# Performance work log

Measured on AMD Instinct MI355X. Metric: run time of the kernel, lower is better.

## Reference

```python
"""One inference step of a hybrid diffusion / flow-matching backbone: DEPTH trunk layers, shared weights.

Each layer: adaLN-modulated RMSNorm -> one combined input projection feeding three parallel mixers
(A: bidirectional RG-LRU with centred width-4 depthwise conv, B: windowed GQA with per-head sink and
2-D axial rotary on latent tokens, C: multi-scale pooling mixer) -> per-branch projection to D_MODEL,
per-channel sigmoid-gated merge, one output projection, gated residual -> adaLN-modulated RMSNorm ->
gated MLP with width-3 depthwise conv before the GELU (ConvGLU) -> gated residual. Final RMSNorm.

Group (i) context pass: x_prompt (BATCH, SEQ, D_MODEL), modulated by c_ctx (D_MODEL,);
  context tokens read only context tokens.
Group (ii) denoising step: x_sample (DEC_BATCH, DEC_SEQ, D_MODEL) latent grid tokens, modulated by
  c (DEC_BATCH, D_MODEL), reading cached per-layer context tensors:
  cache_k   (DEC_BATCH, DEPTH, PAST_LEN, N_KV_HEADS, HEAD_DIM)  context keys (no rotary)
  cache_v   (DEC_BATCH, DEPTH, PAST_LEN, N_KV_HEADS, HEAD_DIM)  context values
  state_lru (DEC_BATCH, DEPTH, 2, D_RNN)  final context RG-LRU state per direction (0 fwd, 1 bwd)
Returns (y_prompt, y_sample, new_cache_k, new_cache_v, new_state_lru):
  y_prompt (BATCH, SEQ, D_MODEL), y_sample (DEC_BATCH, DEC_SEQ, D_MODEL),
  new_cache_k, new_cache_v (BATCH, DEPTH, SEQ, N_KV_HEADS, HEAD_DIM), new_state_lru (BATCH, DEPTH, 2, D_RNN)
"""
import jax, jax.numpy as jnp
from jax import lax

D_MODEL = 1024
BATCH = 32
SEQ = 256
DEPTH = 2
DEC_BATCH = 2
DEC_SEQ = 2048
PAST_LEN = 512

GRID_W = 64
EPS = 1e-6
N_BRANCH = 3
D_RNN = 1024
LRU_HEADS = 8
LRU_BLOCK = D_RNN // LRU_HEADS
LRU_CONV_W = 4
LRU_C = 8.0
N_HEADS = 8
N_KV_HEADS = 2
KV_GROUPS = N_HEADS // N_KV_HEADS
HEAD_DIM = 128
D_ATTN = N_HEADS * HEAD_DIM
D_KV = N_KV_HEADS * HEAD_DIM
WINDOW = 128
BLOCK_Q = 128
ROPE_BASE = 10000.0
NEG_INF = -1e30
D_POOL = 1024
POOL_WINDOWS = (2, 4, 8, 16)
POOL_GROUP = D_POOL // len(POOL_WINDOWS)
D_IN = D_RNN + D_ATTN + 2 * D_KV + D_POOL + N_BRANCH * D_MODEL
D_FF = 2816
FFN_CONV_W = 3


def rmsnorm(x, g):
    xf = x.astype(jnp.float32)
    xf = xf * lax.rsqrt(jnp.mean(xf * xf, axis=-1, keepdims=True) + EPS)
    return xf.astype(x.dtype) * g


def dwconv(x, w, b, pad_left):
    T = x.shape[1]
    width = w.shape[0]
    xp = jnp.pad(x, ((0, 0), (pad_left, width - 1 - pad_left), (0, 0)))
    y = xp[:, 0:T] * w[0]
    for k in range(1, width):
        y = y + xp[:, k:k + T] * w[k]
    return y + b


def linear_scan(a, b, h0):
    b = b.at[:, 0].add(a[:, 0] * h0)

    def combine(left, right):
        a_l, b_l = left
        a_r, b_r = right
        return a_l * a_r, a_r * b_l + b_r

    _, h = lax.associative_scan(combine, (a, b), axis=1)
    return h


def rglru_direction(x, wa, ba, wx, bx, lam, h0):
    B, T, _ = x.shape
    xb = x.reshape(B, T, LRU_HEADS, LRU_BLOCK)
    r = jax.nn.sigmoid(jnp.einsum('bthi,hij->bthj', xb, wa).reshape(B, T, D_RNN) + ba)
    i = jax.nn.sigmoid(jnp.einsum('bthi,hij->bthj', xb, wx).reshape(B, T, D_RNN) + bx)
    log_a = -LRU_C * r * jax.nn.softplus(-lam)
    a = jnp.exp(log_a)
    b = jnp.sqrt(-jnp.expm1(2.0 * log_a)) * (i * x)
    return linear_scan(a, b, h0)


def rglru_bidir(x, p, h0):
    xf = x.astype(jnp.float32)
    h0 = h0.astype(jnp.float32)
    hf = rglru_direction(xf, p['lru_wa'][0], p['lru_ba'][0], p['lru_wx'][0], p['lru_bx'][0],
                         p['lru_lambda'][0], h0[:, 0])
    hb = jnp.flip(rglru_direction(jnp.flip(xf, 1), p['lru_wa'][1], p['lru_ba'][1], p['lru_wx'][1],
                                  p['lru_bx'][1], p['lru_lambda'][1], h0[:, 1]), 1)
    final = jnp.stack([hf[:, -1], hb[:, 0]], axis=1)
    return (hf + hb).astype(x.dtype), final.astype(x.dtype)


def rope_half(x, pos):
    nf = x.shape[-1] // 2
    freqs = ROPE_BASE ** (-jnp.arange(nf, dtype=jnp.float32) / nf)
    ang = pos.astype(jnp.float32)[:, None] * freqs[None, :]
    cos = jnp.cos(ang)[None, :, None, :]
    sin = jnp.sin(ang)[None, :, None, :]
    xf = x.astype(jnp.float32)
    x1, x2 = xf[..., :nf], xf[..., nf:]
    return jnp.concatenate([x1 * cos - x2 * sin, x1 * sin + x2 * cos], axis=-1)


def axial_rope(x):
    T = x.shape[1]
    rows = T // GRID_W
    row, col = jnp.meshgrid(jnp.arange(rows), jnp.arange(GRID_W), indexing='ij')
    half = x.shape[-1] // 2
    out = jnp.concatenate([rope_half(x[..., :half], row.reshape(-1)),
                           rope_half(x[..., half:], col.reshape(-1))], axis=-1)
    return out.astype(x.dtype)


def sink_logits(sink, B):
    return jnp.broadcast_to(sink.astype(jnp.float32).reshape(1, N_KV_HEADS, KV_GROUPS, 1, 1),
                            (B, N_KV_HEADS, KV_GROUPS, BLOCK_Q, 1))


def attn_context(q, k, v, sink):
    B, S = q.shape[:2]
    scale = HEAD_DIM ** -0.5
    sink_b = sink_logits(sink, B)

    def block(j):
        qj = lax.dynamic_slice_in_dim(q, j * BLOCK_Q, BLOCK_Q, axis=1)
        qj = qj.reshape(B, BLOCK_Q, N_KV_HEADS, KV_GROUPS, HEAD_DIM)
        s = jnp.einsum('bqkgd,bckd->bkgqc', qj, k).astype(jnp.float32) * scale
        pr = jax.nn.softmax(jnp.concatenate([s, sink_b], axis=-1), axis=-1)[..., :S]
        o = jnp.einsum('bkgqc,bckd->bqkgd', pr.astype(v.dtype), v)
        return o.reshape(B, BLOCK_Q, D_ATTN)

    out = lax.map(block, jnp.arange(S // BLOCK_Q))
    return jnp.transpose(out, (1, 0, 2, 3)).reshape(B, S, D_ATTN)


def attn_latent(q, k, v, kc, vc, sink):
    B, T = q.shape[:2]
    Lc = kc.shape[1]
    span = BLOCK_Q + 2 * WINDOW
    scale = HEAD_DIM ** -0.5
    kp = jnp.pad(k, ((0, 0), (WINDOW, WINDOW), (0, 0), (0, 0)))
    vp = jnp.pad(v, ((0, 0), (WINDOW, WINDOW), (0, 0), (0, 0)))
    sink_b = sink_logits(sink, B)

    def block(j):
        start = j * BLOCK_Q
        qj = lax.dynamic_slice_in_dim(q, start, BLOCK_Q, axis=1)
        qj = qj.reshape(B, BLOCK_Q, N_KV_HEADS, KV_GROUPS, HEAD_DIM)
        kj = lax.dynamic_slice_in_dim(kp, start, span, axis=1)
        vj = lax.dynamic_slice_in_dim(vp, start, span, axis=1)
        qpos = start + jnp.arange(BLOCK_Q)
        kpos = start - WINDOW + jnp.arange(span)
        valid = ((jnp.abs(qpos[:, None] - kpos[None, :]) <= WINDOW)
                 & (kpos >= 0)[None, :] & (kpos < T)[None, :])
        s_w = jnp.einsum('bqkgd,bwkd->bkgqw', qj, kj).astype(jnp.float32) * scale
        s_w = jnp.where(valid, s_w, NEG_INF)
        s_c = jnp.einsum('bqkgd,bckd->bkgqc', qj, kc).astype(jnp.float32) * scale
        pr = jax.nn.softmax(jnp.concatenate([s_w, s_c, sink_b], axis=-1), axis=-1)
        o = (jnp.einsum('bkgqw,bwkd->bqkgd', pr[..., :span].astype(vj.dtype), vj)
             + jnp.einsum('bkgqc,bckd->bqkgd', pr[..., span:span + Lc].astype(vc.dtype), vc))
        return o.reshape(B, BLOCK_Q, D_ATTN)

    out = lax.map(block, jnp.arange(T // BLOCK_Q))
    return jnp.transpose(out, (1, 0, 2, 3)).reshape(B, T, D_ATTN)


def multiscale_pool(x, w, scale):
    B, T, _ = x.shape
    xf = x.astype(jnp.float32)
    csum = jnp.concatenate([jnp.zeros((B, 1, D_POOL), jnp.float32), jnp.cumsum(xf, axis=1)], axis=1)
    t = jnp.arange(T)
    parts = []
    for gi, win in enumerate(POOL_WINDOWS):
        c0, c1 = gi * POOL_GROUP, (gi + 1) * POOL_GROUP
        lo = jnp.clip(t - win // 2, 0, T)
        hi = jnp.clip(t + win // 2, 0, T)
        cnt = (hi - lo).astype(jnp.float32)[None, :, None]
        mean = (csum[:, hi, c0:c1] - csum[:, lo, c0:c1]) / cnt
        parts.append(mean - xf[..., c0:c1])
    pooled = jnp.stack(parts, axis=2).astype(x.dtype)
    y = jnp.einsum('btgi,gij->btgj', pooled, w).reshape(B, T, D_POOL)
    return y * scale


def trunk_layer(x, mod, p, ctx_k, ctx_v, ctx_h):
    latent = ctx_k is not None
    B, T, _ = x.shape
    shift1, scale1, gate1, shift2, scale2, gate2 = jnp.split(mod, 6, axis=-1)
    h = rmsnorm(x, p['norm1']) * (1.0 + scale1) + shift1
    proj = h @ p['w_in']
    s0 = D_RNN
    s1 = s0 + D_ATTN
    s2 = s1 + D_KV
    s3 = s2 + D_KV
    s4 = s3 + D_POOL
    xa, q, k, v, xc, g = (proj[..., :s0], proj[..., s0:s1], proj[..., s1:s2],
                          proj[..., s2:s3], proj[..., s3:s4], proj[..., s4:])
    xa = dwconv(xa, p['lru_conv'], p['lru_conv_b'], LRU_CONV_W // 2)
    h0 = ctx_h if latent else jnp.zeros((B, 2, D_RNN), x.dtype)
    ya, h_final = rglru_bidir(xa, p, h0)
    q = q.reshape(B, T, N_HEADS, HEAD_DIM)
    k = k.reshape(B, T, N_KV_HEADS, HEAD_DIM)
    v = v.reshape(B, T, N_KV_HEADS, HEAD_DIM)
    if latent:
        yb = attn_latent(axial_rope(q), axial_rope(k), v, ctx_k, ctx_v, p['attn_sink'])
    else:
        yb = attn_context(q, k, v, p['attn_sink'])
    yc = multiscale_pool(xc, p['pool_w'], p['pool_scale'])
    gates = jax.nn.sigmoid(g + p['b_gate']).reshape(B, T, N_BRANCH, D_MODEL)
    merged = (gates[:, :, 0] * (ya @ p['w_branch'][0])
              + gates[:, :, 1] * (yb @ p['w_branch'][1])
              + gates[:, :, 2] * (yc @ p['w_branch'][2]))
    x = x + gate1 * (merged @ p['w_out'])
    h2 = rmsnorm(x, p['norm2']) * (1.0 + scale2) + shift2
    up = h2 @ p['ffn_up']
    gff = dwconv(up[..., :D_FF], p['ffn_conv'], p['ffn_conv_b'], FFN_CONV_W // 2)
    x = x + gate2 * ((jax.nn.gelu(gff) * up[..., D_FF:]) @ p['ffn_down'])
    return x, k, v, h_final


def setup_inputs(seed: int = 0) -> dict:
    key = jax.random.key(seed)
    ks = iter(jax.random.split(key, 32))

    def nrm(shape, s):
        return jax.random.normal(next(ks), shape, jnp.float32) * s

    u = jax.random.uniform(next(ks), (DEPTH, 2, D_RNN), jnp.float32, minval=0.9, maxval=0.999)
    a0 = u ** (1.0 / LRU_C)
    lru_lambda = jnp.log(a0) - jnp.log1p(-a0)
    return {
        'x_prompt': nrm((BATCH, SEQ, D_MODEL), 1.0),
        'x_sample': nrm((DEC_BATCH, DEC_SEQ, D_MODEL), 1.0),
        'cache_k': nrm((DEC_BATCH, DEPTH, PAST_LEN, N_KV_HEADS, HEAD_DIM), 1.0),
        'cache_v': nrm((DEC_BATCH, DEPTH, PAST_LEN, N_KV_HEADS, HEAD_DIM), 1.0),
        'state_lru': nrm((DEC_BATCH, DEPTH, 2, D_RNN), 0.5),
        'c': nrm((DEC_BATCH, D_MODEL), 1.0),
        'c_ctx': nrm((D_MODEL,), 1.0),
        'w_ada': nrm((DEPTH, D_MODEL, 6 * D_MODEL), 0.5 * D_MODEL ** -0.5),
        'b_ada': nrm((DEPTH, 6 * D_MODEL), 0.02),
        'norm1': 1.0 + nrm((DEPTH, D_MODEL), 0.05),
        'norm2': 1.0 + nrm((DEPTH, D_MODEL), 0.05),
        'w_in': nrm((DEPTH, D_MODEL, D_IN), D_MODEL ** -0.5),
        'b_gate': nrm((DEPTH, N_BRANCH * D_MODEL), 0.1),
        'lru_conv': nrm((DEPTH, LRU_CONV_W, D_RNN), LRU_CONV_W ** -0.5),
        'lru_conv_b': nrm((DEPTH, D_RNN), 0.02),
        'lru_wa': nrm((DEPTH, 2, LRU_HEADS, LRU_BLOCK, LRU_BLOCK), LRU_BLOCK ** -0.5),
        'lru_ba': nrm((DEPTH, 2, D_RNN), 0.1),
        'lru_wx': nrm((DEPTH, 2, LRU_HEADS, LRU_BLOCK, LRU_BLOCK), LRU_BLOCK ** -0.5),
        'lru_bx': nrm((DEPTH, 2, D_RNN), 0.1),
        'lru_lambda': lru_lambda,
        'attn_sink': nrm((DEPTH, N_HEADS), 0.5),
        'pool_w': nrm((DEPTH, len(POOL_WINDOWS), POOL_GROUP, POOL_GROUP), POOL_GROUP ** -0.5),
        'pool_scale': 1.0 + nrm((DEPTH, D_POOL), 0.05),
        'w_branch': nrm((DEPTH, N_BRANCH, D_MODEL, D_MODEL), D_MODEL ** -0.5),
        'w_out': nrm((DEPTH, D_MODEL, D_MODEL), D_MODEL ** -0.5),
        'ffn_up': nrm((DEPTH, D_MODEL, 2 * D_FF), D_MODEL ** -0.5),
        'ffn_conv': nrm((DEPTH, FFN_CONV_W, D_FF), FFN_CONV_W ** -0.5),
        'ffn_conv_b': nrm((DEPTH, D_FF), 0.02),
        'ffn_down': nrm((DEPTH, D_FF, D_MODEL), D_FF ** -0.5),
        'final_norm': 1.0 + nrm((D_MODEL,), 0.05),
    }


def reference(x_prompt, x_sample, cache_k, cache_v, state_lru, c, c_ctx, w_ada, b_ada, norm1, norm2,
              w_in, b_gate, lru_conv, lru_conv_b, lru_wa, lru_ba, lru_wx, lru_bx, lru_lambda, attn_sink,
              pool_w, pool_scale, w_branch, w_out, ffn_up, ffn_conv, ffn_conv_b, ffn_down, final_norm):
    xp = x_prompt
    xs = x_sample
    ks, vs, hs = [], [], []
    for l in range(DEPTH):
        p = {
            'norm1': norm1[l], 'norm2': norm2[l], 'w_in': w_in[l], 'b_gate': b_gate[l],
            'lru_conv': lru_conv[l], 'lru_conv_b': lru_conv_b[l], 'lru_wa': lru_wa[l], 'lru_ba': lru_ba[l],
            'lru_wx': lru_wx[l], 'lru_bx': lru_bx[l], 'lru_lambda': lru_lambda[l], 'attn_sink': attn_sink[l],
            'pool_w': pool_w[l], 'pool_scale': pool_scale[l], 'w_branch': w_branch[l], 'w_out': w_out[l],
            'ffn_up': ffn_up[l], 'ffn_conv': ffn_conv[l], 'ffn_conv_b': ffn_conv_b[l], 'ffn_down': ffn_down[l],
        }
        mod_ctx = jax.nn.silu(c_ctx) @ w_ada[l] + b_ada[l]
        mod_lat = (jax.nn.silu(c) @ w_ada[l] + b_ada[l])[:, None, :]
        xp, k_l, v_l, h_l = trunk_layer(xp, mod_ctx, p, None, None, None)
        xs, _, _, _ = trunk_layer(xs, mod_lat, p, cache_k[:, l], cache_v[:, l], state_lru[:, l])
        ks.append(k_l)
        vs.append(v_l)
        hs.append(h_l)
    y_prompt = rmsnorm(xp, final_norm)
    y_sample = rmsnorm(xs, final_norm)
    new_cache_k = jnp.stack(ks, axis=1)
    new_cache_v = jnp.stack(vs, axis=1)
    new_state_lru = jnp.stack(hs, axis=1)
    return (y_prompt, y_sample, new_cache_k, new_cache_v, new_state_lru)
```

## Files before the change

kernel.hip:

```cpp
#include <hip/hip_runtime.h>
#include <hip/hip_cooperative_groups.h>
#include <cstdio>
namespace cg = cooperative_groups;

#define LAS __attribute__((address_space(3)))
typedef unsigned short bf16_t;
typedef short bf16x8 __attribute__((ext_vector_type(8)));
typedef float f32x4 __attribute__((ext_vector_type(4)));
typedef unsigned u32x4 __attribute__((ext_vector_type(4)));
typedef unsigned u32x2 __attribute__((ext_vector_type(2)));
typedef short bf16x4 __attribute__((ext_vector_type(4)));

constexpr int MROWS = 12288, MCTX = 8192;
constexpr size_t S24 = (size_t)MROWS * 1024 * 2;
constexpr size_t OFF_WIN = 0;
constexpr size_t OFF_WBR = OFF_WIN + (size_t)6656 * 1024 * 2;
constexpr size_t OFF_WOUT = OFF_WBR + (size_t)3 * 1024 * 1024 * 2;
constexpr size_t OFF_WUP = OFF_WOUT + (size_t)1024 * 1024 * 2;
constexpr size_t OFF_WDN = OFF_WUP + (size_t)5632 * 1024 * 2;
constexpr size_t OFF_GW = OFF_WDN + (size_t)1024 * 2816 * 2;
constexpr size_t OFF_PW = OFF_GW + (size_t)2 * 8 * 256 * 128 * 2;
constexpr size_t OFF_MOD = OFF_PW + (size_t)4 * 256 * 256 * 2;
constexpr size_t OFF_CK = OFF_MOD + (size_t)2 * 3 * 6144 * 4;
constexpr size_t OFF_CV = OFF_CK + (size_t)2 * 2 * 512 * 256 * 2;
constexpr size_t OFF_ROPE = OFF_CV + (size_t)2 * 2 * 512 * 256 * 2;
constexpr size_t OFF_SUMM = OFF_ROPE + (size_t)2 * 64 * 32 * 4;
constexpr size_t OFF_BAR = OFF_SUMM + (size_t)2 * 2 * 16 * 1024 * 2 * 4;
constexpr size_t OFF_ACT0 = OFF_BAR + 16384;
constexpr size_t OFF_XAQ = OFF_ACT0;
constexpr size_t OFF_XC = OFF_XAQ + 2 * S24;
constexpr size_t OFF_KB = OFF_XC + S24;
constexpr size_t OFF_VB = OFF_KB + (size_t)MROWS * 256 * 2;
constexpr size_t OFF_GT = OFF_VB + (size_t)MROWS * 256 * 2;
constexpr size_t OFF_YB = OFF_GT + S24;
constexpr size_t OFF_PL = OFF_YB + S24;
constexpr size_t OFF_YA = OFF_PL + S24;
constexpr size_t OFF_H = OFF_YA + S24;
constexpr size_t OFF_END = OFF_H + S24;
constexpr size_t OFF_U = OFF_XAQ;
constexpr size_t OFF_ACT = OFF_PL;
constexpr size_t OUT_K = (size_t)MROWS * 1024;
constexpr size_t OUT_V = OUT_K + (size_t)32 * 2 * 256 * 256;
constexpr size_t OUT_H = OUT_V + (size_t)32 * 2 * 256 * 256;

struct Params {
    const float *x_prompt, *x_sample, *cache_k, *cache_v, *state_lru, *c, *c_ctx, *w_ada, *b_ada, *norm1, *norm2,
        *w_in, *b_gate, *lru_conv, *lru_conv_b, *lru_wa, *lru_ba, *lru_wx, *lru_bx, *lru_lambda, *attn_sink,
        *pool_w, *pool_scale, *w_branch, *w_out, *ffn_up, *ffn_conv, *ffn_conv_b, *ffn_down, *final_norm;
    float* out; unsigned char* ws;
};

__device__ __forceinline__ unsigned short f2bf(float f) { unsigned u = __float_as_uint(f); u += 0x7FFFu + ((u >> 16) & 1u); return (unsigned short)(u >> 16); }
__device__ __forceinline__ float bf2f(unsigned short b) { return __uint_as_float(((unsigned)b) << 16); }
__device__ __forceinline__ unsigned pack2(float a, float b) { return (unsigned)f2bf(a) | ((unsigned)f2bf(b) << 16); }
__device__ __forceinline__ int otid() { int t = threadIdx.x; asm volatile("" : "+v"(t)); return t; }
__device__ __forceinline__ float sigmoidf_(float x) { return __builtin_amdgcn_rcpf(1.0f + __expf(-x)); }

constexpr int HTB = 128 * 64 * 2;
__device__ __forceinline__ int lds_byte(int r, int c) { const int st = (r >> 4) * 2 + (c >> 5), rr = r & 15, cc = c & 31, ob = rr * 64 + cc * 2; return st * 1024 + (ob ^ (((ob >> 9) & 1) << 5)); }
__device__ __forceinline__ void stage_rc(int b, int& R, int& C) { const int st = b / 1024, sb = b % 1024, swz = sb ^ (((sb >> 9) & 1) << 5); R = (st >> 1) * 16 + swz / 64; C = (st & 1) * 32 + (swz % 64) / 2; }

struct Unit { const char* a; const char* b; int pm, pn, z; };
struct Sched {
    const char* A; const char* B; int lda, ldb, acol, nM, nN, G, c;
    __device__ __forceinline__ bool next(int i, Unit& u) const {
        const long L = (long)i * G + c; const int nwg = nM * nN; if (L >= nwg) return false;
        int wgid = (int)L; { const int q = nwg / 8, r = nwg % 8, xcd = wgid % 8, off = wgid / 8; wgid = (xcd < r ? xcd * (q + 1) : r * (q + 1) + (xcd - r) * q) + off; }
        const int nig = 8 * nN, gid = wgid / nig, fm = gid * 8, gsz = (nM - fm) < 8 ? (nM - fm) : 8;
        u.pm = fm + ((wgid % nig) % gsz); u.pn = (wgid % nig) / gsz;
        u.a = A + ((size_t)u.pm * 256 * lda + (size_t)u.pn * acol) * 2; u.b = B + (size_t)u.pn * 256 * ldb * 2; u.z = 0; return true;
    }
};
struct MergeSched {
    const char* ws; int lda, ldb, c;
    __device__ __forceinline__ bool next(int i, Unit& u) const {
        if (c >= 192 || i >= 6) return false;
        const int nwg = 192, nN = 4, nM = 48;
        int wgid = c; { const int q = nwg / 8, xcd = wgid % 8, off = wgid / 8; wgid = xcd * q + off; }
        const int nig = 8 * nN, gid = wgid / nig, fm = gid * 8, gsz = (nM - fm) < 8 ? (nM - fm) : 8;
        u.pm = fm + ((wgid % nig) % gsz); u.pn = (wgid % nig) / gsz; u.z = i;
        const int j = i >> 1;
        const size_t aoff = (size_t)u.pm * 256 * 1024 * 2;
        size_t ao = OFF_H, bo = OFF_WIN + (size_t)3584 * 1024 * 2;
        if (i & 1) { bo = OFF_WBR; ao = OFF_YA; if (j == 1) ao = OFF_YB; if (j == 2) ao = OFF_XC; }
        u.a = ws + ao + aoff; u.b = ws + bo + ((size_t)j * 1024 + (size_t)u.pn * 256) * 1024 * 2;
        return true;
    }
};

template <class Epi, class SchedT>
__device__ __forceinline__ void gemm_phase(LAS unsigned char* lds, const SchedT& S, const int K_, const Epi& E) {
    int K = K_; asm volatile("" : "+s"(K));
    int tid_ = threadIdx.x; asm volatile("" : "+v"(tid_));
    const int tid = tid_, wid = __builtin_amdgcn_readfirstlane(tid >> 6), lane = tid & 63, wr = wid >> 2, wc = wid & 3, fr = lane & 15, fq = lane >> 4;
    const int nt = K / 64;
    unsigned voffA[2], voffB[2];
#pragma unroll
    for (int i = 0; i < 2; ++i) { int R, C; stage_rc(tid * 16 + i * 8192, R, C); voffA[i] = (unsigned)(R * S.lda + C) * 2u; voffB[i] = (unsigned)(R * S.ldb + C) * 2u; }
    const size_t kstep = 128;
    const size_t hstepA = (size_t)128 * S.lda * 2, hstepB = (size_t)128 * S.ldb * 2;
    const unsigned ldsw = (unsigned)wid * 1024u;
    const int aoff = lds_byte(wr * 64 + fr, fq * 8), boff = lds_byte(wc * 32 + fr, fq * 8);
#define G_SA(b, h) (((b) * 2 + (h)) * HTB)
#define G_SB(b, h) ((4 + (b) * 2 + (h)) * HTB)
#define G_STAGE(bufoff, gbase, voff) do { _Pragma("unroll") for (int _i = 0; _i < 2; ++_i) \
        __builtin_amdgcn_global_load_lds((const unsigned*)((const char*)(gbase) + (voff)[_i]), (LAS unsigned*)(lds + (bufoff) + ldsw + _i * 8192), 16, 0, 0); } while (0)
#define G_LDA(dst, b, h) do { _Pragma("unroll") for (int m = 0; m < 4; ++m) _Pragma("unroll") for (int k = 0; k < 2; ++k) dst[m][k] = *(const LAS bf16x8*)(lds + G_SA(b, h) + aoff + m * 2048 + k * 1024); } while (0)
#define G_LDB(dst, b, h) do { _Pragma("unroll") for (int n = 0; n < 2; ++n) _Pragma("unroll") for (int k = 0; k < 2; ++k) dst[n][k] = *(const LAS bf16x8*)(lds + G_SB(b, h) + boff + n * 2048 + k * 1024); } while (0)
#define G_MMA(ai, bj, At, Bt) do { __builtin_amdgcn_s_setprio(1); _Pragma("unroll") for (int m = 0; m < 4; ++m) _Pragma("unroll") for (int n = 0; n < 2; ++n) _Pragma("unroll") for (int k = 0; k < 2; ++k) \
        acc[ai][bj][m][n] = __builtin_amdgcn_mfma_f32_16x16x32_bf16(Bt[n][k], At[m][k], acc[ai][bj][m][n], 0, 0, 0); __builtin_amdgcn_s_setprio(0); } while (0)
#define G_WAIT_V(n) asm volatile("s_waitcnt vmcnt(" #n ")" ::: "memory")
#define G_WAIT_L(n) asm volatile("s_waitcnt lgkmcnt(" #n ")" ::: "memory")
#define G_BAR __builtin_amdgcn_s_barrier()
#define G_SCHED __builtin_amdgcn_sched_barrier(0)
    Unit cur, nxt; int ui = 0;
    if (!S.next(0, cur)) return;
    f32x4 acc[2][2][4][2];
#pragma unroll
    for (int a = 0; a < 2; ++a)
#pragma unroll
        for (int b = 0; b < 2; ++b)
#pragma unroll
            for (int m = 0; m < 4; ++m)
#pragma unroll
                for (int n = 0; n < 2; ++n) acc[a][b][m][n] = (f32x4){0.f, 0.f, 0.f, 0.f};
    bf16x8 At[4][2], B0[2][2], B1[2][2];
    const char* cA = cur.a; const char* cB = cur.b;
    G_STAGE(G_SB(0, 0), cB, voffB); G_STAGE(G_SA(0, 0), cA, voffA); G_STAGE(G_SB(0, 1), cB + hstepB, voffB); G_STAGE(G_SA(0, 1), cA + hstepA, voffA);
    if (wr == 1) G_BAR;
    G_WAIT_V(4); G_BAR;
    G_STAGE(G_SB(1, 0), cB + kstep, voffB); G_STAGE(G_SA(1, 0), cA + kstep, voffA); G_STAGE(G_SB(1, 1), cB + hstepB + kstep, voffB);
    G_WAIT_V(6); G_BAR;
    for (;;) {
        const bool has_next = S.next(ui + 1, nxt);
        const char* nA = has_next ? nxt.a : cA; const char* nB = has_next ? nxt.b : cB;
        for (int t = 0; t < nt; t += 2) {
            const bool last = (t == nt - 2);
            const char* a1 = cA + (size_t)(t + 1) * kstep;
            const char* a2 = last ? nA : cA + (size_t)(t + 2) * kstep; const char* b2 = last ? nB : cB + (size_t)(t + 2) * kstep;
            const char* a3 = a2 + kstep; const char* b3 = b2 + kstep;
            G_LDB(B0, 0, 0); G_SCHED; G_LDA(At, 0, 0); G_STAGE(G_SA(1, 1), a1 + hstepA, voffA);
            G_WAIT_L(8); G_BAR; G_WAIT_L(0); G_MMA(0, 0, At, B0); G_BAR; G_SCHED;
            G_LDB(B1, 0, 1); G_STAGE(G_SB(0, 0), b2, voffB);
            G_BAR; G_WAIT_L(0); G_MMA(0, 1, At, B1); G_BAR;
            G_LDA(At, 0, 1); G_STAGE(G_SA(0, 0), a2, voffA);
            G_BAR; G_WAIT_L(0); G_MMA(1, 0, At, B0); G_BAR; G_SCHED;
            G_STAGE(G_SB(0, 1), b2 + hstepB, voffB);
            G_WAIT_V(6); G_BAR; G_MMA(1, 1, At, B1); G_BAR;
            G_LDB(B0, 1, 0); G_SCHED; G_LDA(At, 1, 0); G_STAGE(G_SA(0, 1), a2 + hstepA, voffA);
            G_WAIT_L(8); G_BAR; G_WAIT_L(0); G_MMA(0, 0, At, B0); G_BAR; G_SCHED;
            G_LDB(B1, 1, 1); G_STAGE(G_SB(1, 0), b3, voffB);
            G_BAR; G_WAIT_L(0); G_MMA(0, 1, At, B1); G_BAR;
            G_LDA(At, 1, 1); G_STAGE(G_SA(1, 0), a3, voffA);
            G_BAR; G_WAIT_L(0); G_MMA(1, 0, At, B0); G_BAR; G_SCHED;
            G_STAGE(G_SB(1, 1), b3 + hstepB, voffB);
            G_WAIT_V(6); G_BAR; G_MMA(1, 1, At, B1); G_BAR;
        }
        E(acc, cur, wr, wc, fr, fq);
        if (!has_next) break;
#pragma unroll
        for (int a = 0; a < 2; ++a)
#pragma unroll
            for (int b = 0; b < 2; ++b)
#pragma unroll
                for (int m = 0; m < 4; ++m)
#pragma unroll
                    for (int n = 0; n < 2; ++n) acc[a][b][m][n] = (f32x4){0.f, 0.f, 0.f, 0.f};
        cur = nxt; cA = nA; cB = nB; ++ui;
    }
    G_WAIT_V(0);
    if (wr == 0) G_BAR;
    G_BAR;
#undef G_SA
#undef G_SB
#undef G_STAGE
#undef G_LDA
#undef G_LDB
#undef G_MMA
#undef G_WAIT_V
#undef G_WAIT_L
#undef G_BAR
#undef G_SCHED
}

#define EPI_LOOP_BEGIN \
    _Pragma("unroll") for (int ai = 0; ai < 2; ++ai) _Pragma("unroll") for (int m = 0; m < 4; ++m) { const int row = u.pm * 256 + wr * 64 + fr + ai * 128 + m * 16; \
    _Pragma("unroll") for (int bj = 0; bj < 2; ++bj) _Pragma("unroll") for (int n = 0; n < 2; ++n) { const int cl = wc * 32 + 4 * fq + bj * 128 + n * 16; const f32x4 v = acc[ai][bj][m][n];
#define EPI_LOOP_END } }

__device__ __forceinline__ int seq_group(int row) { return row < MCTX ? 0 : 1 + ((row - MCTX) >> 11); }

struct EpiIn {
    bf16_t* xaq; bf16_t* xc; bf16_t* kb; bf16_t* vb; float* outk; float* outv; const float* rc; int l;
    __device__ __forceinline__ void operator()(const f32x4 (&acc)[2][2][4][2], const Unit& u, int wr, int wc, int fr, int fq) const {
        const int pn = u.pn; const bool qk = pn >= 4 && pn <= 8;
        bf16_t* dst; int ld, cbase; float* fo = nullptr;
        if (pn < 4) { dst = xaq; ld = 1024; cbase = pn * 256; }
        else if (pn < 8) { dst = xaq + (size_t)MROWS * 1024; ld = 1024; cbase = pn * 256 - 1024; }
        else if (pn == 8) { dst = kb; ld = 256; cbase = 0; fo = outk; }
        else if (pn == 9) { dst = vb; ld = 256; cbase = 0; fo = outv; }
        else { dst = xc; ld = 1024; cbase = pn * 256 - 2560; }
        const int hh = wc >> 1, i0 = 16 * (wc & 1) + 4 * fq;
        const int c1 = cbase + (qk ? 64 * hh + i0 : wc * 32 + 4 * fq), dc = qk ? 32 : 16;
        const bool rope = qk && u.pm >= 32;
#pragma unroll
        for (int ai = 0; ai < 2; ++ai) {
            f32x4 csm[4], snm[4];
#pragma unroll
            for (int m = 0; m < 4; ++m) { csm[m] = (f32x4){1.f, 1.f, 1.f, 1.f}; snm[m] = (f32x4){0.f, 0.f, 0.f, 0.f};
                if (rope) { const int row = u.pm * 256 + wr * 64 + fr + ai * 128 + m * 16; const int t = (row - MCTX) & 2047; const int pos = hh == 0 ? (t >> 6) : (t & 63);
                    csm[m] = *(const f32x4*)(rc + pos * 32 + i0); snm[m] = *(const f32x4*)(rc + 2048 + pos * 32 + i0); } }
#pragma unroll
            for (int m = 0; m < 4; ++m) {
                const int row = u.pm * 256 + wr * 64 + fr + ai * 128 + m * 16;
                const f32x4 cs = csm[m], sn = snm[m];
                bf16_t* dp = dst + (size_t)row * ld + c1;
                float* fp = fo + ((size_t)(((row >> 8) * 2 + l) * 256 + (row & 255))) * 256 + c1;
#pragma unroll
                for (int bj = 0; bj < 2; ++bj) {
                    const f32x4 x1 = acc[ai][bj][m][0], x2 = acc[ai][bj][m][1];
                    const f32x4 o1 = x1 * cs - x2 * sn, o2 = x1 * sn + x2 * cs;
                    uint2 p1, p2; p1.x = pack2(o1[0], o1[1]); p1.y = pack2(o1[2], o1[3]); p2.x = pack2(o2[0], o2[1]); p2.y = pack2(o2[2], o2[3]);
                    *(uint2*)(dp + bj * 128) = p1; *(uint2*)(dp + bj * 128 + dc) = p2;
                    if (fo != nullptr && row < MCTX) { *(f32x4*)(fp + bj * 128) = o1; *(f32x4*)(fp + bj * 128 + dc) = o2; }
                }
            }
        }
    }
};
struct EpiGate {
    bf16_t* gt; const float* bias;
    __device__ __forceinline__ void operator()(const f32x4 (&acc)[2][2][4][2], const Unit& u, int wr, int wc, int fr, int fq) const {
        const int c0 = u.pn * 256 + wc * 32 + 4 * fq;
        f32x4 bb[4];
#pragma unroll
        for (int g = 0; g < 4; ++g) bb[g] = *(const f32x4*)(bias + c0 + (g >> 1) * 128 + (g & 1) * 16);
#pragma unroll
        for (int ai = 0; ai < 2; ++ai)
#pragma unroll
            for (int m = 0; m < 4; ++m) { const int row = u.pm * 256 + wr * 64 + fr + ai * 128 + m * 16;
#pragma unroll
                for (int g = 0; g < 4; ++g) { const f32x4 v = acc[ai][g >> 1][m][g & 1];
                    uint2 pk; pk.x = pack2(sigmoidf_(v[0] + bb[g][0]), sigmoidf_(v[1] + bb[g][1])); pk.y = pack2(sigmoidf_(v[2] + bb[g][2]), sigmoidf_(v[3] + bb[g][3]));
                    *(uint2*)(gt + (size_t)row * 1024 + c0 + (g >> 1) * 128 + (g & 1) * 16) = pk; } }
    }
};
template <int j> struct EpiBranch {
    const bf16_t* gt; float* tmp; bf16_t* mg;
    __device__ __forceinline__ void operator()(const f32x4 (&acc)[2][2][4][2], const Unit& u, int wr, int wc, int fr, int fq) const {
        const int c0 = u.pn * 256 + wc * 32 + 4 * fq;
#pragma unroll
        for (int ai = 0; ai < 2; ++ai)
#pragma unroll
            for (int m = 0; m < 4; ++m) {
                const unsigned ro = (unsigned)(u.pm * 256 + wr * 64 + fr + ai * 128 + m * 16) * 1024u + (unsigned)c0;
                uint2 gp[4]; f32x4 tv[4];
#pragma unroll
                for (int g = 0; g < 4; ++g) { const unsigned o = ro + (g >> 1) * 128 + (g & 1) * 16;
                    gp[g] = *(const uint2*)(gt + o); tv[g] = (f32x4){0.f, 0.f, 0.f, 0.f}; if (j != 0) tv[g] = *(const f32x4*)(tmp + o); }
#pragma unroll
                for (int g = 0; g < 4; ++g) { const unsigned o = ro + (g >> 1) * 128 + (g & 1) * 16;
                    const f32x4 v = acc[ai][g >> 1][m][g & 1];
                    f32x4 r = tv[g];
                    r[0] += v[0] * bf2f((unsigned short)(gp[g].x & 0xffff)); r[1] += v[1] * bf2f((unsigned short)(gp[g].x >> 16));
                    r[2] += v[2] * bf2f((unsigned short)(gp[g].y & 0xffff)); r[3] += v[3] * bf2f((unsigned short)(gp[g].y >> 16));
                    if (j != 2) *(f32x4*)(tmp + o) = r;
                    else { uint2 pk; pk.x = pack2(r[0], r[1]); pk.y = pack2(r[2], r[3]); *(uint2*)(mg + o) = pk; } }
            }
    }
};
struct EpiMerge {
    bf16_t* gt; const float* bgate; float* tmp; bf16_t* mg;
    __device__ __forceinline__ void operator()(const f32x4 (&acc)[2][2][4][2], const Unit& u, int wr, int wc, int fr, int fq) const {
        const int j = u.z >> 1;
        if ((u.z & 1) == 0) { EpiGate E{gt, bgate + j * 1024}; E(acc, u, wr, wc, fr, fq); }
        else if (j == 0) { EpiBranch<0> E{gt, tmp, mg}; E(acc, u, wr, wc, fr, fq); }
        else if (j == 1) { EpiBranch<1> E{gt, tmp, mg}; E(acc, u, wr, wc, fr, fq); }
        else { EpiBranch<2> E{gt, tmp, mg}; E(acc, u, wr, wc, fr, fq); }
    }
};
struct EpiRes {
    float* x; const float* mod; int goff;
    __device__ __forceinline__ void operator()(const f32x4 (&acc)[2][2][4][2], const Unit& u, int wr, int wc, int fr, int fq) const {
        const float* gsrc = mod + seq_group(u.pm * 256) * 6144 + goff;
        const int c0 = u.pn * 256 + wc * 32 + 4 * fq;
        f32x4 gg[4];
#pragma unroll
        for (int g = 0; g < 4; ++g) gg[g] = *(const f32x4*)(gsrc + c0 + (g >> 1) * 128 + (g & 1) * 16);
#pragma unroll
        for (int ai = 0; ai < 2; ++ai)
#pragma unroll
            for (int mp = 0; mp < 2; ++mp) {
                f32x4 xv[8];
#pragma unroll
                for (int k = 0; k < 8; ++k) { const int m = mp * 2 + (k >> 2), g = k & 3; xv[k] = *(const f32x4*)(x + ((unsigned)(u.pm * 256 + wr * 64 + fr + ai * 128 + m * 16) * 1024u + (unsigned)(c0 + (g >> 1) * 128 + (g & 1) * 16))); }
#pragma unroll
                for (int k = 0; k < 8; ++k) { const int m = mp * 2 + (k >> 2), g = k & 3; *(f32x4*)(x + ((unsigned)(u.pm * 256 + wr * 64 + fr + ai * 128 + m * 16) * 1024u + (unsigned)(c0 + (g >> 1) * 128 + (g & 1) * 16))) = xv[k] + gg[g] * acc[ai][g >> 1][m][g & 1]; }
            }
    }
};
struct EpiBf {
    bf16_t* dst; int ld;
    __device__ __forceinline__ void operator()(const f32x4 (&acc)[2][2][4][2], const Unit& u, int wr, int wc, int fr, int fq) const {
        EPI_LOOP_BEGIN
            const int col = u.pn * 256 + cl;
            uint2 pk; pk.x = pack2(v[0], v[1]); pk.y = pack2(v[2], v[3]);
            *(uint2*)(dst + (size_t)row * ld + col) = pk;
        EPI_LOOP_END
    }
};
struct EpiPool {
    bf16_t* dst; const float* scale;
    __device__ __forceinline__ void operator()(const f32x4 (&acc)[2][2][4][2], const Unit& u, int wr, int wc, int fr, int fq) const {
        const int c0 = u.pn * 256 + wc * 32 + 4 * fq;
        f32x4 sc[4];
#pragma unroll
        for (int g = 0; g < 4; ++g) sc[g] = *(const f32x4*)(scale + c0 + (g >> 1) * 128 + (g & 1) * 16);
#pragma unroll
        for (int ai = 0; ai < 2; ++ai)
#pragma unroll
            for (int m = 0; m < 4; ++m) { const int row = u.pm * 256 + wr * 64 + fr + ai * 128 + m * 16;
#pragma unroll
                for (int g = 0; g < 4; ++g) { const f32x4 v = acc[ai][g >> 1][m][g & 1] * sc[g];
                    uint2 pk; pk.x = pack2(v[0], v[1]); pk.y = pack2(v[2], v[3]);
                    *(uint2*)(dst + (size_t)row * 1024 + c0 + (g >> 1) * 128 + (g & 1) * 16) = pk; } }
    }
};

struct TileDesc { const float* src; int lds_; bf16_t* dst; int ldd, k0, n0, perm; };
__device__ __forceinline__ int swap45(int p) { return (p & ~48) | ((p & 16) << 1) | ((p & 32) >> 1); }
__device__ __forceinline__ TileDesc weight_tile(const Params& P, int l, int t) {
    unsigned char* ws = P.ws; TileDesc d; int r = t; d.perm = 0;
    if (r < 1664) { d.src = P.w_in + (size_t)l * 1024 * 6656; d.lds_ = 6656; d.dst = (bf16_t*)(ws + OFF_WIN); d.ldd = 1024; d.k0 = (r / 104) * 64; d.n0 = (r % 104) * 64; d.perm = (d.n0 >= 1024 && d.n0 < 2304) ? 1 : 0; }
    else if ((r -= 1664) < 768) { const int j = r / 256; r %= 256; d.src = P.w_branch + (size_t)(l * 3 + j) * 1024 * 1024; d.lds_ = 1024; d.dst = (bf16_t*)(ws + OFF_WBR) + (size_t)j * 1024 * 1024; d.ldd = 1024; d.k0 = (r / 16) * 64; d.n0 = (r % 16) * 64; }
    else if ((r -= 768) < 128) { const int mat = r / 64; r %= 64; const int dh = r / 4; r %= 4;
        d.src = (mat ? P.lru_wx : P.lru_wa) + (size_t)(l * 16 + dh) * 128 * 128; d.lds_ = 128; d.dst = (bf16_t*)(ws + OFF_GW) + (size_t)dh * 256 * 128 + (size_t)mat * 128 * 128; d.ldd = 128; d.k0 = (r / 2) * 64; d.n0 = (r % 2) * 64; }
    else if ((r -= 128) < 64) { const int g = r / 16; r %= 16; d.src = P.pool_w + (size_t)(l * 4 + g) * 256 * 256; d.lds_ = 256; d.dst = (bf16_t*)(ws + OFF_PW) + (size_t)g * 256 * 256; d.ldd = 256; d.k0 = (r / 4) * 64; d.n0 = (r % 4) * 64; }
    else if ((r -= 64) < 256) { d.src = P.w_out + (size_t)l * 1024 * 1024; d.lds_ = 1024; d.dst = (bf16_t*)(ws + OFF_WOUT); d.ldd = 1024; d.k0 = (r / 16) * 64; d.n0 = (r % 16) * 64; }
    else if ((r -= 256) < 1408) { d.src = P.ffn_up + (size_t)l * 1024 * 5632; d.lds_ = 5632; d.dst = (bf16_t*)(ws + OFF_WUP); d.ldd = 1024; d.k0 = (r / 88) * 64; d.n0 = (r % 88) * 64; }
    else { r -= 1408; d.src = P.ffn_down + (size_t)l * 2816 * 1024; d.lds_ = 1024; d.dst = (bf16_t*)(ws + OFF_WDN); d.ldd = 2816; d.k0 = (r / 16) * 64; d.n0 = (r % 16) * 64; }
    return d;
}
__device__ void convert_weights(const Params& P, int l, LAS unsigned char* lds, int t_begin, int t_end, int first, int stride) {
    LAS bf16_t* sm = (LAS bf16_t*)lds;
    const int tid = otid();
    const int kk0 = tid >> 4, n4 = (tid & 15) * 4, nn = tid >> 3, ck = tid & 7;
    int t = t_begin + first;
    if (t >= t_end) return;
    TileDesc d = weight_tile(P, l, t);
    f32x4 v0 = *(const f32x4*)(d.src + (size_t)(d.k0 + kk0) * d.lds_ + d.n0 + n4), v1 = *(const f32x4*)(d.src + (size_t)(d.k0 + kk0 + 32) * d.lds_ + d.n0 + n4);
    for (;;) {
        __syncthreads();
#pragma unroll
        for (int e = 0; e < 4; ++e) { sm[(n4 + e) * 72 + kk0] = f2bf(v0[e]); sm[(n4 + e) * 72 + kk0 + 32] = f2bf(v1[e]); }
        __syncthreads();
        const TileDesc cur = d; const int tn = t + stride; const bool more = tn < t_end;
        if (more) { d = weight_tile(P, l, tn); v0 = *(const f32x4*)(d.src + (size_t)(d.k0 + kk0) * d.lds_ + d.n0 + n4); v1 = *(const f32x4*)(d.src + (size_t)(d.k0 + kk0 + 32) * d.lds_ + d.n0 + n4); }
        const u32x4 o = *(const LAS u32x4*)(sm + nn * 72 + ck * 8);
        const int nrow = cur.perm ? swap45(cur.n0 + nn) : (cur.n0 + nn);
        *(u32x4*)(cur.dst + (size_t)nrow * cur.ldd + cur.k0 + ck * 8) = o;
        if (!more) break;
        t = tn;
    }
    __syncthreads();
}

__device__ void phase0(const Params& P, LAS unsigned char* lds) {
    const int tid = otid(), G = gridDim.x, c = blockIdx.x;
    { const size_t n4 = (size_t)MROWS * 1024 / 4, nc4 = (size_t)MCTX * 1024 / 4;
      for (size_t i = (size_t)c * 512 + tid; i < n4; i += (size_t)G * 512) {
          const float4 v = i < nc4 ? ((const float4*)P.x_prompt)[i] : ((const float4*)P.x_sample)[i - nc4];
          ((float4*)P.out)[i] = v; } }
    { bf16_t* ck = (bf16_t*)(P.ws + OFF_CK); bf16_t* cv = (bf16_t*)(P.ws + OFF_CV);
      for (int i = c * 512 + tid; i < 2 * 2 * 512 * 256; i += G * 512) {
          const int e = i & 255, t = (i >> 8) & 511, b = (i >> 17) & 1, l = i >> 18;
          const size_t si = ((size_t)((b * 2 + l) * 512 + t)) * 256 + e;
          ck[i] = f2bf(P.cache_k[si]); cv[i] = f2bf(P.cache_v[si]); } }
    { float* rc = (float*)(P.ws + OFF_ROPE); float* rs = rc + 2048;
      for (int i = c * 512 + tid; i < 2048; i += G * 512) {
          const int pos = i >> 5, k = i & 31; const float fr = powf(10000.0f, -(float)k / 32.0f); const float ang = (float)pos * fr;
          rc[i] = cosf(ang); rs[i] = sinf(ang); } }
    { LAS float* sv = (LAS float*)lds;
      LAS float* red = sv + 3072;
      __syncthreads();
      for (int i = tid; i < 3072; i += 512) { const int s = i >> 10, k = i & 1023; const float x = s == 0 ? P.c_ctx[k] : P.c[(s - 1) * 1024 + k]; sv[i] = x / (1.0f + expf(-x)); }
      __syncthreads();
      float* mod = (float*)(P.ws + OFF_MOD);
      for (int it = c; it < 384; it += G) {
          const int l = it / 192, cg_ = it % 192, cl = tid & 31, kg = tid >> 5, col = cg_ * 32 + cl;
          const float* w = P.w_ada + (size_t)l * 1024 * 6144 + col;
          float a0 = 0.f, a1 = 0.f, a2 = 0.f;
#pragma unroll 16
          for (int k = kg * 64; k < kg * 64 + 64; ++k) { const float wv = w[(size_t)k * 6144]; a0 += sv[k] * wv; a1 += sv[1024 + k] * wv; a2 += sv[2048 + k] * wv; }
          red[(kg * 3 + 0) * 32 + cl] = a0; red[(kg * 3 + 1) * 32 + cl] = a1; red[(kg * 3 + 2) * 32 + cl] = a2;
          __syncthreads();
          if (tid < 96) { const int s = tid >> 5, cc = tid & 31; float sum = 0.f;
#pragma unroll
              for (int g = 0; g < 16; ++g) sum += red[(g * 3 + s) * 32 + cc];
              mod[(size_t)(l * 3 + s) * 6144 + cg_ * 32 + cc] = sum + P.b_ada[l * 6144 + cg_ * 32 + cc]; }
          __syncthreads();
      } }
}

__device__ void norm_phase(const float* __restrict__ X, const float* __restrict__ gw, const float* __restrict__ mod, int shift_off, int scale_off, bf16_t* __restrict__ H) {
    const int tid = otid(); const int lane = tid & 63, wv = blockIdx.x * 8 + (tid >> 6), nw = gridDim.x * 8;
    for (int row = wv; row < MROWS; row += nw) {
        const float* md = mod + seq_group(row) * 6144;
        f32x4 v[4]; float ss = 0.f;
#pragma unroll
        for (int i = 0; i < 4; ++i) { v[i] = *(const f32x4*)(X + (size_t)row * 1024 + i * 256 + lane * 4); ss += v[i][0] * v[i][0] + v[i][1] * v[i][1] + v[i][2] * v[i][2] + v[i][3] * v[i][3]; }
#pragma unroll
        for (int o = 32; o >= 1; o >>= 1) ss += __shfl_xor(ss, o);
        const float rstd = rsqrtf(ss * (1.0f / 1024.0f) + 1e-6f);
#pragma unroll
        for (int i = 0; i < 4; ++i) { const int col = i * 256 + lane * 4;
            const f32x4 g = *(const f32x4*)(gw + col), sc = *(const f32x4*)(md + scale_off + col), sh = *(const f32x4*)(md + shift_off + col);
            f32x4 h;
#pragma unroll
            for (int e = 0; e < 4; ++e) h[e] = v[i][e] * rstd * g[e] * (1.0f + sc[e]) + sh[e];
            uint2 pk; pk.x = pack2(h[0], h[1]); pk.y = pack2(h[2], h[3]);
            *(uint2*)(H + (size_t)row * 1024 + col) = pk; }
    }
}
__device__ void final_norm_phase(float* X, const float* __restrict__ gw) {
    const int tid = otid(); const int lane = tid & 63, wv = blockIdx.x * 8 + (tid >> 6), nw = gridDim.x * 8;
    for (int row = wv; row < MROWS; row += nw) {
        f32x4 v[4]; float ss = 0.f;
#pragma unroll
        for (int i = 0; i < 4; ++i) { v[i] = *(const f32x4*)(X + (size_t)row * 1024 + i * 256 + lane * 4); ss += v[i][0] * v[i][0] + v[i][1] * v[i][1] + v[i][2] * v[i][2] + v[i][3] * v[i][3]; }
#pragma unroll
        for (int o = 32; o >= 1; o >>= 1) ss += __shfl_xor(ss, o);
        const float rstd = rsqrtf(ss * (1.0f / 1024.0f) + 1e-6f);
#pragma unroll
        for (int i = 0; i < 4; ++i) { const int col = i * 256 + lane * 4; const f32x4 g = *(const f32x4*)(gw + col);
            f32x4 h;
#pragma unroll
            for (int e = 0; e < 4; ++e) h[e] = v[i][e] * rstd * g[e];
            *(f32x4*)(X + (size_t)row * 1024 + col) = h; }
    }
}

__device__ void pool_phase(const bf16_t* __restrict__ XC, bf16_t* __restrict__ PL) {
    const int tid = otid();
    for (int idx = blockIdx.x * 512 + tid; idx < (MROWS / 16) * 128; idx += gridDim.x * 512) {
        const int rs = (idx >> 7) * 16, ch = (idx & 127) * 8, g = ch >> 8, half = 1 << g;
        const int T = rs < MCTX ? 256 : 2048, row0 = rs < MCTX ? (rs & ~255) : MCTX + ((rs - MCTX) & ~2047), tl0 = rs - row0;
        const bf16_t* base = XC + (size_t)row0 * 1024 + ch;
        float s[8];
#pragma unroll
        for (int e = 0; e < 8; ++e) s[e] = 0.f;
        { const int lo = max(tl0 - half, 0), hi = min(tl0 + half, T);
          for (int t = lo; t < hi; ++t) { const bf16x8 x = *(const bf16x8*)(base + (size_t)t * 1024);
#pragma unroll
              for (int e = 0; e < 8; ++e) s[e] += bf2f((unsigned short)x[e]); } }
#pragma unroll 4
        for (int i = 0; i < 16; ++i) {
            const int t = tl0 + i;
            const int lo = max(t - half, 0), hi = min(t + half, T);
            const bf16x8 xs = *(const bf16x8*)(base + (size_t)t * 1024);
            const float inv = 1.0f / (float)(hi - lo);
            u32x4 o; o.x = pack2(s[0] * inv - bf2f((unsigned short)xs[0]), s[1] * inv - bf2f((unsigned short)xs[1])); o.y = pack2(s[2] * inv - bf2f((unsigned short)xs[2]), s[3] * inv - bf2f((unsigned short)xs[3]));
            o.z = pack2(s[4] * inv - bf2f((unsigned short)xs[4]), s[5] * inv - bf2f((unsigned short)xs[5])); o.w = pack2(s[6] * inv - bf2f((unsigned short)xs[6]), s[7] * inv - bf2f((unsigned short)xs[7]));
            *(u32x4*)(PL + (size_t)(row0 + t) * 1024 + ch) = o;
            if (t + half < T) { const bf16x8 x = *(const bf16x8*)(base + (size_t)(t + half) * 1024);
#pragma unroll
                for (int e = 0; e < 8; ++e) s[e] += bf2f((unsigned short)x[e]); }
            if (t - half >= 0) { const bf16x8 x = *(const bf16x8*)(base + (size_t)(t - half) * 1024);
#pragma unroll
                for (int e = 0; e < 8; ++e) s[e] -= bf2f((unsigned short)x[e]); }
        }
    }
}
__device__ __forceinline__ float gelu_tanh(float x) { const float y = 0.7978845608028654f * (x + 0.044715f * x * x * x); const float t = 1.0f - 2.0f * __builtin_amdgcn_rcpf(1.0f + __expf(2.0f * y)); return 0.5f * x * (1.0f + t); }
__device__ void act_phase(const bf16_t* __restrict__ U, bf16_t* __restrict__ ACT, const float* __restrict__ cw, const float* __restrict__ cb) {
    const int tid = otid();
    for (int idx = blockIdx.x * 512 + tid; idx < (MROWS / 16) * 352; idx += gridDim.x * 512) {
        const int rs = (idx / 352) * 16, ch = (idx % 352) * 8;
        const int T = rs < MCTX ? 256 : 2048, row0 = rs < MCTX ? (rs & ~255) : MCTX + ((rs - MCTX) & ~2047), tl0 = rs - row0;
        float w0[8], w1[8], w2[8], bb[8];
#pragma unroll
        for (int e = 0; e < 8; ++e) { w0[e] = cw[ch + e]; w1[e] = cw[2816 + ch + e]; w2[e] = cw[5632 + ch + e]; bb[e] = cb[ch + e]; }
        const bf16_t* up = U + (size_t)rs * 5632 + ch;
        const bf16x8 zero = (bf16x8){0, 0, 0, 0, 0, 0, 0, 0};
        bf16x8 um = tl0 > 0 ? *(const bf16x8*)(up - 5632) : zero;
        bf16x8 u0 = *(const bf16x8*)up;
#pragma unroll 4
        for (int i = 0; i < 16; ++i) {
            const bf16x8 un = (tl0 + i < T - 1) ? *(const bf16x8*)(up + (size_t)(i + 1) * 5632) : zero;
            const bf16x8 vv = *(const bf16x8*)(up + (size_t)i * 5632 + 2816);
            float r[8];
#pragma unroll
            for (int e = 0; e < 8; ++e) { const float gff = w0[e] * bf2f((unsigned short)um[e]) + w1[e] * bf2f((unsigned short)u0[e]) + w2[e] * bf2f((unsigned short)un[e]) + bb[e];
                r[e] = gelu_tanh(gff) * bf2f((unsigned short)vv[e]); }
            u32x4 o; o.x = pack2(r[0], r[1]); o.y = pack2(r[2], r[3]); o.z = pack2(r[4], r[5]); o.w = pack2(r[6], r[7]);
            *(u32x4*)(ACT + (size_t)(rs + i) * 2816 + ch) = o;
            um = u0; u0 = un;
        }
    }
}

__device__ __forceinline__ void rope8(bf16x8& x1, bf16x8& x2, const float* __restrict__ cs, const float* __restrict__ sn) {
#pragma unroll
    for (int e = 0; e < 8; ++e) { const float a = bf2f((unsigned short)x1[e]), b = bf2f((unsigned short)x2[e]); const float c = cs[e], s = sn[e];
        x1[e] = (short)f2bf(a * c - b * s); x2[e] = (short)f2bf(a * s + b * c); }
}
constexpr int VT_OFF = 64 * 272;
constexpr int ABUF = 64 * 272 + 128 * 144;
__device__ void attn_unit(const Params& P, int l, int u, LAS unsigned char* lds) {
    int tid_ = threadIdx.x; asm volatile("" : "+v"(tid_));
    const int tid = tid_, w = tid >> 6, lane = tid & 63, fr = lane & 15, fq = lane >> 4;
    const bf16_t* Q = (const bf16_t*)(P.ws + OFF_XAQ) + (size_t)MROWS * 1024;
    const bf16_t* KB = (const bf16_t*)(P.ws + OFF_KB); const bf16_t* VB = (const bf16_t*)(P.ws + OFF_VB);
    const bf16_t* CK = (const bf16_t*)(P.ws + OFF_CK); const bf16_t* CV = (const bf16_t*)(P.ws + OFF_CV);
    bf16_t* YB = (bf16_t*)(P.ws + OFF_YB);
    bool lat; int head, row0, T, qstart, bidx;
    if (u < 256) { lat = true; bidx = u >> 7; const int rem = u & 127; head = rem >> 4; qstart = (rem & 15) * 128; T = 2048; row0 = MCTX + bidx * 2048; }
    else { const int v = u - 256; lat = false; bidx = 0; const int seq = v >> 4, rem = v & 15; head = rem >> 1; qstart = (rem & 1) * 128; T = 256; row0 = seq * 256; }
    const int kvh = head >> 2;
    const int qpos = qstart + w * 16 + fr;
    bf16x8 qf[4];
    { const bf16_t* qp = Q + (size_t)(row0 + qpos) * 1024 + head * 128 + fq * 8;
#pragma unroll
      for (int kk = 0; kk < 4; ++kk) qf[kk] = *(const bf16x8*)(qp + kk * 32); }
    float m_run = P.attn_sink[l * 8 + head]; float l_run = (fq == 0) ? 1.0f : 0.0f;
    f32x4 o[8];
#pragma unroll
    for (int dt = 0; dt < 8; ++dt) o[dt] = (f32x4){0.f, 0.f, 0.f, 0.f};
    int wlo = 0, nwt = 4;
    if (lat) { wlo = max(0, qstart - 128); const int whi = min(T, qstart + 256); nwt = (whi - wlo) >> 6; }
    const int ntiles = nwt + (lat ? 8 : 0);
    const float scale = 0.08838834764831845f;
    const int lkey = tid >> 3, lp = tid & 7;
    bf16x8 pk1, pk2, pv0, pv1;
    auto tile_load = [&](int ti) {
        const bf16_t* ksrc; const bf16_t* vsrc;
        if (ti < nwt) { const int k0 = wlo + ti * 64; ksrc = KB + (size_t)(row0 + k0) * 256 + kvh * 128; vsrc = VB + (size_t)(row0 + k0) * 256 + kvh * 128; }
        else { const int k0 = (ti - nwt) * 64; const size_t o_ = ((size_t)((l * 2 + bidx) * 512 + k0)) * 256 + kvh * 128; ksrc = CK + o_; vsrc = CV + o_; }
        const bf16_t* kr = ksrc + (size_t)lkey * 256; pk1 = *(const bf16x8*)(kr + lp * 8); pk2 = *(const bf16x8*)(kr + (lp + 8) * 8);
        pv0 = *(const bf16x8*)(vsrc + (size_t)lane * 256 + w * 8); pv1 = *(const bf16x8*)(vsrc + (size_t)lane * 256 + (w + 8) * 8); };
    auto tile_store = [&](int b) {
        LAS unsigned char* kb_ = lds + b * ABUF; LAS unsigned char* vb_ = kb_ + VT_OFF;
        *(LAS bf16x8*)(kb_ + lkey * 272 + lp * 16) = pk1; *(LAS bf16x8*)(kb_ + lkey * 272 + (lp + 8) * 16) = pk2;
#pragma unroll
        for (int e = 0; e < 8; ++e) { *(LAS bf16_t*)(vb_ + (w * 8 + e) * 144 + lane * 2) = (bf16_t)pv0[e]; *(LAS bf16_t*)(vb_ + ((w + 8) * 8 + e) * 144 + lane * 2) = (bf16_t)pv1[e]; } };
    tile_load(0);
    __syncthreads();
    tile_store(0);
    if (ntiles > 1) tile_load(1);
    for (int ti = 0; ti < ntiles; ++ti) {
        const bool win = ti < nwt; const int k0 = win ? wlo + ti * 64 : (ti - nwt) * 64;
        __syncthreads();
        if (ti + 1 < ntiles) tile_store((ti + 1) & 1);
        if (ti + 2 < ntiles) tile_load(ti + 2);
        LAS unsigned char* kb_ = lds + (ti & 1) * ABUF; LAS unsigned char* vb_ = kb_ + VT_OFF;
        f32x4 s[4];
#pragma unroll
        for (int nt = 0; nt < 4; ++nt) { s[nt] = (f32x4){0.f, 0.f, 0.f, 0.f};
#pragma unroll
            for (int kk = 0; kk < 4; ++kk) { const bf16x8 a = *(const LAS bf16x8*)(kb_ + (nt * 16 + fr) * 272 + kk * 64 + fq * 16); s[nt] = __builtin_amdgcn_mfma_f32_16x16x32_bf16(a, qf[kk], s[nt], 0, 0, 0); } }
        float mt = -3.0e38f;
#pragma unroll
        for (int nt = 0; nt < 4; ++nt)
#pragma unroll
            for (int j = 0; j < 4; ++j) { float v = s[nt][j] * scale;
                if (lat && win) { const int kp = k0 + nt * 16 + fq * 4 + j; const int dd = qpos - kp; if (dd > 128 || dd < -128) v = -1.0e30f; }
                s[nt][j] = v; mt = fmaxf(mt, v); }
        mt = fmaxf(mt, __shfl_xor(mt, 16)); mt = fmaxf(mt, __shfl_xor(mt, 32));
        const float mn = fmaxf(m_run, mt); const float alpha = __expf(m_run - mn); m_run = mn;
        float ps = 0.f;
#pragma unroll
        for (int nt = 0; nt < 4; ++nt)
#pragma unroll
            for (int j = 0; j < 4; ++j) { const float p = __expf(s[nt][j] - mn); ps += p; s[nt][j] = p; }
        l_run = l_run * alpha + ps;
#pragma unroll
        for (int dt = 0; dt < 8; ++dt) o[dt] = o[dt] * alpha;
#pragma unroll
        for (int s2 = 0; s2 < 2; ++s2) {
            u32x4 pu; pu[0] = pack2(s[2 * s2][0], s[2 * s2][1]); pu[1] = pack2(s[2 * s2][2], s[2 * s2][3]); pu[2] = pack2(s[2 * s2 + 1][0], s[2 * s2 + 1][1]); pu[3] = pack2(s[2 * s2 + 1][2], s[2 * s2 + 1][3]);
            const bf16x8 pf = __builtin_bit_cast(bf16x8, pu);
#pragma unroll
            for (int dt = 0; dt < 8; ++dt) {
                const bf16x4 lo = *(const LAS bf16x4*)(vb_ + (dt * 16 + fr) * 144 + (s2 * 32 + fq * 4) * 2);
                const bf16x4 hi = *(const LAS bf16x4*)(vb_ + (dt * 16 + fr) * 144 + (s2 * 32 + 16 + fq * 4) * 2);
                const bf16x8 af = __builtin_shufflevector(lo, hi, 0, 1, 2, 3, 4, 5, 6, 7);
                o[dt] = __builtin_amdgcn_mfma_f32_16x16x32_bf16(af, pf, o[dt], 0, 0, 0);
            }
        }
    }
    float lt = l_run; lt += __shfl_xor(lt, 16); lt += __shfl_xor(lt, 32);
    const float inv = 1.0f / lt;
    bf16_t* yp = YB + (size_t)(row0 + qpos) * 1024 + head * 128 + fq * 4;
#pragma unroll
    for (int dt = 0; dt < 8; ++dt) { uint2 pk; pk.x = pack2(o[dt][0] * inv, o[dt][1] * inv); pk.y = pack2(o[dt][2] * inv, o[dt][3] * inv); *(uint2*)(yp + dt * 16) = pk; }
}

constexpr int YT_OFF = 256 * 272;
template <int MODE, int D, int NSC>
__device__ __forceinline__ void lru_dir(const Params& P, int l, int s, int cchunk, int h, LAS unsigned char* lds, int w, int fr, int fq) {
    const bool lat = s >= 32; const int row0 = lat ? MCTX + (s - 32) * 2048 : s * 256; const int t0 = cchunk * (NSC * 64);
    constexpr int NCH = 2048 / (NSC * 64);
    const bf16_t* GW = (const bf16_t*)(P.ws + OFF_GW);
    bf16_t* YA = (bf16_t*)(P.ws + OFF_YA);
    float* SUMM = (float*)(P.ws + OFF_SUMM);
    const int chl = 16 * w + fr, ch = h * 128 + chl;
    bf16x8 bwa[4], bwx[4];
    { const bf16_t* gp = GW + ((size_t)(D * 8 + h) * 256 + chl) * 128 + fq * 8;
#pragma unroll
      for (int kk = 0; kk < 4; ++kk) { bwa[kk] = *(const bf16x8*)(gp + kk * 32); bwx[kk] = *(const bf16x8*)(gp + 128 * 128 + kk * 32); } }
    const int pidx = (l * 2 + D) * 1024 + ch;
    const float ba = P.lru_ba[pidx], bx = P.lru_bx[pidx];
    const float lam = P.lru_lambda[pidx];
    const float c8 = -8.0f * log1pf(expf(-lam));
    float carry = 0.f;
    if (MODE == 0 && lat) {
        const int b = s - 32;
        carry = P.state_lru[((size_t)(b * 2 + l) * 2 + D) * 1024 + ch];
        if (D == 0) { for (int cc = 0; cc < cchunk; ++cc) { const float* sp = SUMM + ((size_t)((b * 2 + 0) * 16 + cc) * 1024 + ch) * 2; carry = sp[1] + sp[0] * carry; } }
        else { for (int cc = NCH - 1; cc > cchunk; --cc) { const float* sp = SUMM + ((size_t)((b * 2 + 1) * 16 + cc) * 1024 + ch) * 2; carry = sp[1] + sp[0] * carry; } }
    }
    float ptot = 1.0f;
#pragma unroll 1
    for (int sci = 0; sci < NSC; ++sci) {
        const int sc = D == 0 ? sci : NSC - 1 - sci;
        f32x4 r[4], g[4];
#pragma unroll
        for (int m = 0; m < 4; ++m) { r[m] = (f32x4){0.f, 0.f, 0.f, 0.f}; g[m] = (f32x4){0.f, 0.f, 0.f, 0.f};
#pragma unroll
            for (int kk = 0; kk < 4; ++kk) { const bf16x8 a = *(const LAS bf16x8*)(lds + (sc * 64 + m * 16 + fr) * 272 + kk * 64 + fq * 16);
                r[m] = __builtin_amdgcn_mfma_f32_16x16x32_bf16(a, bwa[kk], r[m], 0, 0, 0); g[m] = __builtin_amdgcn_mfma_f32_16x16x32_bf16(a, bwx[kk], g[m], 0, 0, 0); } }
#pragma unroll
        for (int mi = 0; mi < 4; ++mi) {
            const int m = D == 0 ? mi : 3 - mi;
            float av[4], bv[4];
#pragma unroll
            for (int j = 0; j < 4; ++j) {
                const float ea = 1.0f + __expf(-(r[m][j] + ba)), eb = 1.0f + __expf(-(g[m][j] + bx));
                const float inv = __builtin_amdgcn_rcpf(ea * eb);
                const float rr = inv * eb, ii = inv * ea;
                const float la = c8 * rr; const float a = __expf(la); const float z = 2.0f * la;
                const float em = (z > -0.05f) ? -z * (1.0f + z * (0.5f + z * (0.16666667f + z * 0.041666667f))) : 1.0f - a * a;
                const float x = bf2f(*(const LAS bf16_t*)(lds + (sc * 64 + m * 16 + fq * 4 + j) * 272 + chl * 2));
                av[j] = a; bv[j] = __builtin_amdgcn_sqrtf(em) * ii * x;
            }
            float p4, h4;
            p4 = av[0] * av[1] * av[2] * av[3];
            if (D == 0) h4 = ((bv[0] * av[1] + bv[1]) * av[2] + bv[2]) * av[3] + bv[3];
            else h4 = ((bv[3] * av[2] + bv[2]) * av[1] + bv[1]) * av[0] + bv[0];
            float pq[4], hq[4];
#pragma unroll
            for (int f = 0; f < 4; ++f) { pq[f] = __shfl(p4, fr + 16 * f); hq[f] = __shfl(h4, fr + 16 * f); }
            float cin = carry, mycin = 0.f;
#pragma unroll
            for (int fi = 0; fi < 4; ++fi) { const int f = D == 0 ? fi : 3 - fi; if (f == fq) mycin = cin; cin = hq[f] + pq[f] * cin; }
            carry = cin;
            if (MODE == 1) ptot *= pq[0] * pq[1] * pq[2] * pq[3];
            if (MODE == 0) {
                float hh = mycin; float y[4];
#pragma unroll
                for (int ji = 0; ji < 4; ++ji) { const int j = D == 0 ? ji : 3 - ji; hh = av[j] * hh + bv[j]; y[j] = hh; }
#pragma unroll
                for (int j = 0; j < 4; ++j) {
                    LAS bf16_t* yp = (LAS bf16_t*)(lds + YT_OFF + (sc * 64 + m * 16 + fq * 4 + j) * 272 + chl * 2);
                    if (D == 0) *yp = f2bf(y[j]);
                    else *yp = f2bf(bf2f(*yp) + y[j]);
                }
            }
        }
    }
    if (MODE == 0 && !lat && fq == 0) P.out[OUT_H + ((size_t)(s * 2 + l) * 2 + D) * 1024 + ch] = carry;
    if (MODE == 1 && fq == 0) { float* sp = SUMM + ((size_t)(((s - 32) * 2 + D) * 16 + cchunk) * 1024 + ch) * 2; sp[0] = ptot; sp[1] = carry; }
}
template <int MODE, int NSC>
__device__ void lru_unit(const Params& P, int l, int s, int cchunk, int h, LAS unsigned char* lds) {
    int tid_ = threadIdx.x; asm volatile("" : "+v"(tid_));
    const int tid = tid_, w = tid >> 6, lane = tid & 63, fr = lane & 15, fq = lane >> 4;
    const bool lat = s >= 32; const int T = lat ? 2048 : 256; const int row0 = lat ? MCTX + (s - 32) * 2048 : s * 256; const int t0 = cchunk * (NSC * 64);
    const bf16_t* XA = (const bf16_t*)(P.ws + OFF_XAQ);
    __syncthreads();
    {
        const int ck = tid & 15, ch = h * 128 + ck * 8;
        const float* cw = P.lru_conv + (size_t)l * 4096 + ch; const float* cb = P.lru_conv_b + l * 1024 + ch;
        float wk[4][8], bk[8];
#pragma unroll
        for (int e = 0; e < 8; ++e) { bk[e] = cb[e];
#pragma unroll
            for (int k = 0; k < 4; ++k) wk[k][e] = cw[k * 1024 + e]; }
#pragma unroll 2
        for (int it = 0; it < 2 * NSC; ++it) {
            const int t = (tid >> 4) + it * 32;
            float a8[8];
#pragma unroll
            for (int e = 0; e < 8; ++e) a8[e] = bk[e];
#pragma unroll
            for (int k = 0; k < 4; ++k) { const int tt = t0 + t + k - 2;
                if (tt >= 0 && tt < T) { const bf16x8 x = *(const bf16x8*)(XA + (size_t)(row0 + tt) * 1024 + ch);
#pragma unroll
                    for (int e = 0; e < 8; ++e) a8[e] += wk[k][e] * bf2f((unsigned short)x[e]); } }
            u32x4 o; o.x = pack2(a8[0], a8[1]); o.y = pack2(a8[2], a8[3]); o.z = pack2(a8[4], a8[5]); o.w = pack2(a8[6], a8[7]);
            *(LAS u32x4*)(lds + t * 272 + ck * 16) = o;
        }
    }
    __syncthreads();
    lru_dir<MODE, 0, NSC>(P, l, s, cchunk, h, lds, w, fr, fq);
    lru_dir<MODE, 1, NSC>(P, l, s, cchunk, h, lds, w, fr, fq);
    if (MODE == 0) {
        bf16_t* YA = (bf16_t*)(P.ws + OFF_YA);
        __syncthreads();
#pragma unroll
        for (int it = 0; it < 2 * NSC; ++it) { const int t = (tid >> 4) + it * 32, ck = tid & 15;
            const u32x4 v = *(const LAS u32x4*)(lds + YT_OFF + t * 272 + ck * 16);
            *(u32x4*)(YA + (size_t)(row0 + t0 + t) * 1024 + h * 128 + ck * 8) = v; }
    }
}


#define XB_TMO      128
#define XB_XCNT(j)  (256  + 64 * (j))
#define XB_XSUB(j)  (1280 + 64 * (j))
#define XB_XGEN(j)  (2304 + 64 * (j))
#define XB_TOP      3328
#define XB_TOPGEN   3392
#define XCD_BAR_WORDS 3456
#define XB_SPIN_CAP (1u << 18)
__device__ __forceinline__ unsigned xb_ld(unsigned* p)              { return __hip_atomic_load(p, __ATOMIC_RELAXED, __HIP_MEMORY_SCOPE_AGENT); }
__device__ __forceinline__ unsigned xb_add(unsigned* p, unsigned v) { return __hip_atomic_fetch_add(p, v, __ATOMIC_RELAXED, __HIP_MEMORY_SCOPE_AGENT); }
__device__ __forceinline__ unsigned xb_xcc_id() { return (unsigned)__builtin_amdgcn_s_getreg((3 << 11) | 20) & 0xFu; }
#define XB_SPIN(cond, bar) do { unsigned _sp = 0; while (cond) { __builtin_amdgcn_s_sleep(1); \
    if ((++_sp & 255u) == 0u) { if (xb_ld(&(bar)[XB_TMO])) break; if (_sp > XB_SPIN_CAP) { atomicAdd(&(bar)[XB_TMO], 1u); break; } } } } while (0)
struct XcdBarrier { unsigned* bar; unsigned x; volatile LAS unsigned* st; };
__device__ __forceinline__ XcdBarrier xcd_barrier_post(unsigned* bar, volatile LAS unsigned* st) {
    XcdBarrier b; b.bar = bar; b.x = xb_xcc_id(); b.st = st;
    if (threadIdx.x == 0) (void)xb_add(&bar[XB_XCNT(b.x)], 1u);
    return b;
}
__device__ __forceinline__ void xcd_barrier_complete(unsigned* bar, unsigned x, unsigned& nloc, unsigned& nx) {
    const unsigned G = gridDim.x * gridDim.y * gridDim.z;
    unsigned sum, cnt, mine, sp = 0u;
    for (;;) {
        sum = 0u; cnt = 0u; mine = 0u;
#pragma unroll
        for (unsigned j = 0; j < 16; ++j) { const unsigned c = xb_ld(&bar[XB_XCNT(j)]); sum += c; cnt += (c > 0u) ? 1u : 0u; mine = (j == x) ? c : mine; }
        if (sum == G) break;
        __builtin_amdgcn_s_sleep(1);
        if ((++sp & 255u) == 0u) { if (xb_ld(&bar[XB_TMO])) break; if (sp > XB_SPIN_CAP) { atomicAdd(&bar[XB_TMO], 1u); break; } }
    }
    nloc = mine > 0u ? mine : 1u; nx = cnt > 0u ? cnt : 1u;
}
__device__ __noinline__ void xcd_barrier_(unsigned* bbar, unsigned bx, volatile LAS unsigned* bst) {
    XcdBarrier b; b.bar = bbar; b.x = bx; b.st = bst;
    asm volatile("s_waitcnt vmcnt(0)" ::: "memory");
    __syncthreads();
    if (threadIdx.x == 0) {
        unsigned* bar = b.bar;
        __builtin_amdgcn_s_waitcnt(0);
        unsigned nloc = b.st[0], nx = b.st[1];
        if (nloc == 0u) { xcd_barrier_complete(bar, b.x, nloc, nx); b.st[0] = nloc; b.st[1] = nx; }
        const unsigned old = xb_add(&bar[XB_XSUB(b.x)], 1u);
        const unsigned gen = old / nloc;
        if (old + 1u == (gen + 1u) * nloc) {
            __builtin_amdgcn_fence(__ATOMIC_RELEASE, "agent");
            asm volatile("s_waitcnt vmcnt(0)" ::: "memory");
            const unsigned og = xb_add(&bar[XB_TOP], 1u);
            const unsigned tg = og / nx;
            if (og + 1u == (tg + 1u) * nx) xb_add(&bar[XB_TOPGEN], 1u);
            else XB_SPIN(xb_ld(&bar[XB_TOPGEN]) == tg, bar);
            __builtin_amdgcn_fence(__ATOMIC_ACQUIRE, "agent");
            xb_add(&bar[XB_XGEN(b.x)], 1u);
            asm volatile("s_waitcnt vmcnt(0)" ::: "memory");
        } else {
            XB_SPIN(xb_ld(&bar[XB_XGEN(b.x)]) == gen, bar);
            __builtin_amdgcn_fence(__ATOMIC_ACQUIRE, "agent");
            asm volatile("s_waitcnt vmcnt(0)" ::: "memory");
        }
    }
    __syncthreads();
}

#ifndef REPMASK
#define REPMASK 0
#endif
#define REPLOOP(i) _Pragma("unroll 1") for (int rep_ = 0; rep_ < 1 + ((REPMASK >> (i)) & 1); ++rep_)
__global__ __launch_bounds__(512, 2) void mega(Params P) {
    extern __shared__ __attribute__((aligned(16))) unsigned char shm[];
    LAS unsigned char* lds = (LAS unsigned char*)shm;
    cg::grid_group grid = cg::this_grid();
    if (threadIdx.x == 0) *(LAS u32x4*)(lds + 147456) = (u32x4){0u, 0u, 0u, 0u};
    __syncthreads();
    const XcdBarrier xb = xcd_barrier_post((unsigned*)(P.ws + OFF_BAR), (volatile LAS unsigned*)(lds + 147456));
    const int G = gridDim.x, c = blockIdx.x;
    unsigned char* ws = P.ws;
    float* X = P.out;
    bf16_t* H = (bf16_t*)(ws + OFF_H);
    const float* MOD = (const float*)(ws + OFF_MOD);

    phase0(P, lds);
    grid.sync();
    for (int l = 0; l < 2; ++l) {
        const float* mod = MOD + (size_t)l * 3 * 6144;
        REPLOOP(0) convert_weights(P, l, lds, 0, (G > 192) ? 2624 : 4992, c, G);
        REPLOOP(1) norm_phase(X, P.norm1 + l * 1024, mod, 0, 1024, H);
        xcd_barrier_(xb.bar, xb.x, xb.st);
        REPLOOP(2) { Sched S{(const char*)H, (const char*)(ws + OFF_WIN), 1024, 1024, 0, 48, 14, G, c};
          EpiIn E{(bf16_t*)(ws + OFF_XAQ), (bf16_t*)(ws + OFF_XC), (bf16_t*)(ws + OFF_KB), (bf16_t*)(ws + OFF_VB), P.out + OUT_K, P.out + OUT_V, (const float*)(ws + OFF_ROPE), l};
          gemm_phase(lds, S, 1024, E); }
        xcd_barrier_(xb.bar, xb.x, xb.st);
        REPLOOP(3) pool_phase((const bf16_t*)(ws + OFF_XC), (bf16_t*)(ws + OFF_PL));
        for (int it = c; it < 1280; it += G) {
            if (it < 256) { REPLOOP(4) attn_unit(P, l, it, lds); }
            else if (it < 512) { const int v = it - 256; REPLOOP(5) lru_unit<0, 4>(P, l, v >> 3, 0, v & 7, lds); }
            else if (it < 768) { const int q = it - 512; REPLOOP(5) lru_unit<1, 2>(P, l, 32 + (q >> 7), (q >> 3) & 15, q & 7, lds); }
            else { REPLOOP(7) attn_unit(P, l, it - 768 + 256, lds); }
        }
        xcd_barrier_(xb.bar, xb.x, xb.st);
        { Sched S{(const char*)(ws + OFF_PL), (const char*)(ws + OFF_PW), 1024, 256, 256, 48, 4, G, c};
          EpiPool E{(bf16_t*)(ws + OFF_XC), P.pool_scale + l * 1024};
          gemm_phase(lds, S, 256, E); }
#ifndef NO_LRU
        for (int it = G - 1 - c; it < 256; it += G) lru_unit<0, 2>(P, l, 32 + (it >> 7), (it >> 3) & 15, it & 7, lds);
#endif
        xcd_barrier_(xb.bar, xb.x, xb.st);
        REPLOOP(6) { MergeSched S{(const char*)ws, 1024, 1024, c};
          EpiMerge E{(bf16_t*)(ws + OFF_GT), P.b_gate + l * 3072, (float*)(ws + OFF_XAQ), (bf16_t*)(ws + OFF_PL)};
          gemm_phase(lds, S, 1024, E); }
        if (G > 192 && c >= 192) convert_weights(P, l, lds, 2624, 4992, c - 192, G - 192);
        xcd_barrier_(xb.bar, xb.x, xb.st);
        { Sched S{(const char*)(ws + OFF_PL), (const char*)(ws + OFF_WOUT), 1024, 1024, 0, 48, 4, G, c};
          EpiRes E{X, mod, 2048};
          gemm_phase(lds, S, 1024, E); }
        xcd_barrier_(xb.bar, xb.x, xb.st);
        norm_phase(X, P.norm2 + l * 1024, mod, 3072, 4096, H);
        xcd_barrier_(xb.bar, xb.x, xb.st);
        REPLOOP(9) { Sched S{(const char*)H, (const char*)(ws + OFF_WUP), 1024, 1024, 0, 48, 22, G, c};
          EpiBf E{(bf16_t*)(ws + OFF_U), 5632};
          gemm_phase(lds, S, 1024, E); }
        xcd_barrier_(xb.bar, xb.x, xb.st);
        REPLOOP(10) act_phase((const bf16_t*)(ws + OFF_U), (bf16_t*)(ws + OFF_ACT), P.ffn_conv + (size_t)l * 3 * 2816, P.ffn_conv_b + l * 2816);
        xcd_barrier_(xb.bar, xb.x, xb.st);
        { Sched S{(const char*)(ws + OFF_ACT), (const char*)(ws + OFF_WDN), 2816, 2816, 0, 48, 4, G, c};
          EpiRes E{X, mod, 5120};
          gemm_phase(lds, S, 2816, E); }
        xcd_barrier_(xb.bar, xb.x, xb.st);
    }
    final_norm_phase(X, P.final_norm);
}

extern "C" void kernel_launch(void* const* d_in, const int* in_sizes, int n_in, void* d_out, int out_size, void* d_ws, size_t ws_size, hipStream_t stream) {
    constexpr size_t kDynLds = 147456 + 16;
    static int grid_blocks = 0;
    if (!grid_blocks) {
        int dev = 0, cus = 0, per_cu = 0;
        hipGetDevice(&dev);
        hipDeviceGetAttribute(&cus, hipDeviceAttributeMultiprocessorCount, dev);
        hipFuncSetAttribute((const void*)mega, hipFuncAttributeMaxDynamicSharedMemorySize, (int)kDynLds);
        hipOccupancyMaxActiveBlocksPerMultiprocessor(&per_cu, mega, 512, kDynLds);
        if (per_cu < 1) per_cu = 1;
        if (per_cu > 1) per_cu = 1;
        grid_blocks = cus * per_cu;
    }
    Params p{};
    const float** pp = (const float**)&p;
    for (int i = 0; i < 30; ++i) pp[i] = (const float*)d_in[i];
    p.out = (float*)d_out; p.ws = (unsigned char*)d_ws;
    if (ws_size < OFF_END) { fprintf(stderr, "workspace too small: %zu < %zu\n", ws_size, (size_t)OFF_END); }
    hipMemsetAsync((unsigned char*)d_ws + OFF_BAR, 0, 16384, stream);
    void* args[] = {&p};
    hipError_t e = hipLaunchCooperativeKernel((void*)mega, dim3(grid_blocks), dim3(512), args, kDynLds, stream);
    if (e != hipSuccess) fprintf(stderr, "cooperative launch failed: %s (grid %d)\n", hipGetErrorString(e), grid_blocks);
}
```

Measured before the change: 2.001 ms.

## Hide weight conversion behind GEMMs, use 192-row tiles, deepen attention prefetch

```diff
diff --git a/kernel.hip b/kernel.hip
--- a/kernel.hip
+++ b/kernel.hip
@@ -60,27 +60,27 @@
 __device__ __forceinline__ int lds_byte(int r, int c) { const int st = (r >> 4) * 2 + (c >> 5), rr = r & 15, cc = c & 31, ob = rr * 64 + cc * 2; return st * 1024 + (ob ^ (((ob >> 9) & 1) << 5)); }
 __device__ __forceinline__ void stage_rc(int b, int& R, int& C) { const int st = b / 1024, sb = b % 1024, swz = sb ^ (((sb >> 9) & 1) << 5); R = (st >> 1) * 16 + swz / 64; C = (st & 1) * 32 + (swz % 64) / 2; }
 
-struct Unit { const char* a; const char* b; int pm, pn, z; };
+struct Unit { const char* a; const char* b; int pm, pn, z, row0, m192; };
 struct Sched {
-    const char* A; const char* B; int lda, ldb, acol, nM, nN, G, c;
+    const char* A; const char* B; int lda, ldb, acol, nM, nN, G, c, tm;
     __device__ __forceinline__ bool next(int i, Unit& u) const {
         const long L = (long)i * G + c; const int nwg = nM * nN; if (L >= nwg) return false;
         int wgid = (int)L; { const int q = nwg / 8, r = nwg % 8, xcd = wgid % 8, off = wgid / 8; wgid = (xcd < r ? xcd * (q + 1) : r * (q + 1) + (xcd - r) * q) + off; }
         const int nig = 8 * nN, gid = wgid / nig, fm = gid * 8, gsz = (nM - fm) < 8 ? (nM - fm) : 8;
         u.pm = fm + ((wgid % nig) % gsz); u.pn = (wgid % nig) / gsz;
-        u.a = A + ((size_t)u.pm * 256 * lda + (size_t)u.pn * acol) * 2; u.b = B + (size_t)u.pn * 256 * ldb * 2; u.z = 0; return true;
+        u.a = A + ((size_t)u.pm * tm * lda + (size_t)u.pn * acol) * 2; u.b = B + (size_t)u.pn * 256 * ldb * 2; u.z = 0; u.row0 = u.pm * tm; u.m192 = (tm == 192); return true;
     }
 };
 struct MergeSched {
     const char* ws; int lda, ldb, c;
     __device__ __forceinline__ bool next(int i, Unit& u) const {
         if (c >= 192 || i >= 6) return false;
-        const int nwg = 192, nN = 4, nM = 48;
-        int wgid = c; { const int q = nwg / 8, xcd = wgid % 8, off = wgid / 8; wgid = xcd * q + off; }
-        const int nig = 8 * nN, gid = wgid / nig, fm = gid * 8, gsz = (nM - fm) < 8 ? (nM - fm) : 8;
-        u.pm = fm + ((wgid % nig) % gsz); u.pn = (wgid % nig) / gsz; u.z = i;
+        const int nN = 4;
+        int wgid = c; { const int q = 24, xcd = wgid % 8, off = wgid / 8; wgid = xcd * q + off; }
+        const int nig = 8 * nN, gid = wgid / nig, fm = gid * 8;
+        u.pm = fm + ((wgid % nig) % 8); u.pn = (wgid % nig) / 8; u.z = i; u.row0 = u.pm * 256; u.m192 = 0;
         const int j = i >> 1;
-        const size_t aoff = (size_t)u.pm * 256 * 1024 * 2;
+        const size_t aoff = (size_t)u.row0 * 1024 * 2;
         size_t ao = OFF_H, bo = OFF_WIN + (size_t)3584 * 1024 * 2;
         if (i & 1) { bo = OFF_WBR; ao = OFF_YA; if (j == 1) ao = OFF_YB; if (j == 2) ao = OFF_XC; }
         u.a = ws + ao + aoff; u.b = ws + bo + ((size_t)j * 1024 + (size_t)u.pn * 256) * 1024 * 2;
@@ -88,7 +88,7 @@
     }
 };
 
-template <class Epi, class SchedT>
+template <class Epi, class SchedT, bool M192 = false>
 __device__ __forceinline__ void gemm_phase(LAS unsigned char* lds, const SchedT& S, const int K_, const Epi& E) {
     int K = K_; asm volatile("" : "+s"(K));
     int tid_ = threadIdx.x; asm volatile("" : "+v"(tid_));
@@ -107,7 +107,7 @@
         __builtin_amdgcn_global_load_lds((const unsigned*)((const char*)(gbase) + (voff)[_i]), (LAS unsigned*)(lds + (bufoff) + ldsw + _i * 8192), 16, 0, 0); } while (0)
 #define G_LDA(dst, b, h) do { _Pragma("unroll") for (int m = 0; m < 4; ++m) _Pragma("unroll") for (int k = 0; k < 2; ++k) dst[m][k] = *(const LAS bf16x8*)(lds + G_SA(b, h) + aoff + m * 2048 + k * 1024); } while (0)
 #define G_LDB(dst, b, h) do { _Pragma("unroll") for (int n = 0; n < 2; ++n) _Pragma("unroll") for (int k = 0; k < 2; ++k) dst[n][k] = *(const LAS bf16x8*)(lds + G_SB(b, h) + boff + n * 2048 + k * 1024); } while (0)
-#define G_MMA(ai, bj, At, Bt) do { __builtin_amdgcn_s_setprio(1); _Pragma("unroll") for (int m = 0; m < 4; ++m) _Pragma("unroll") for (int n = 0; n < 2; ++n) _Pragma("unroll") for (int k = 0; k < 2; ++k) \
+#define G_MMA(ai, bj, At, Bt) do { if (M192 && (ai) == 1 && wr == 1) break; __builtin_amdgcn_s_setprio(1); _Pragma("unroll") for (int m = 0; m < 4; ++m) _Pragma("unroll") for (int n = 0; n < 2; ++n) _Pragma("unroll") for (int k = 0; k < 2; ++k) \
         acc[ai][bj][m][n] = __builtin_amdgcn_mfma_f32_16x16x32_bf16(Bt[n][k], At[m][k], acc[ai][bj][m][n], 0, 0, 0); __builtin_amdgcn_s_setprio(0); } while (0)
 #define G_WAIT_V(n) asm volatile("s_waitcnt vmcnt(" #n ")" ::: "memory")
 #define G_WAIT_L(n) asm volatile("s_waitcnt lgkmcnt(" #n ")" ::: "memory")
@@ -236,13 +236,13 @@
 #pragma unroll
         for (int g = 0; g < 4; ++g) bb[g] = *(const f32x4*)(bias + c0 + (g >> 1) * 128 + (g & 1) * 16);
 #pragma unroll
-        for (int ai = 0; ai < 2; ++ai)
-#pragma unroll
-            for (int m = 0; m < 4; ++m) { const int row = u.pm * 256 + wr * 64 + fr + ai * 128 + m * 16;
+        for (int ai = 0; ai < 2; ++ai) { if (ai == 1 && u.m192 && wr == 1) continue;
+#pragma unroll
+            for (int m = 0; m < 4; ++m) { const int row = u.row0 + wr * 64 + fr + ai * 128 + m * 16;
 #pragma unroll
                 for (int g = 0; g < 4; ++g) { const f32x4 v = acc[ai][g >> 1][m][g & 1];
                     uint2 pk; pk.x = pack2(sigmoidf_(v[0] + bb[g][0]), sigmoidf_(v[1] + bb[g][1])); pk.y = pack2(sigmoidf_(v[2] + bb[g][2]), sigmoidf_(v[3] + bb[g][3]));
-                    *(uint2*)(gt + (size_t)row * 1024 + c0 + (g >> 1) * 128 + (g & 1) * 16) = pk; } }
+                    *(uint2*)(gt + (size_t)row * 1024 + c0 + (g >> 1) * 128 + (g & 1) * 16) = pk; } } }
     }
 };
 template <int j> struct EpiBranch {
@@ -250,10 +250,10 @@
     __device__ __forceinline__ void operator()(const f32x4 (&acc)[2][2][4][2], const Unit& u, int wr, int wc, int fr, int fq) const {
         const int c0 = u.pn * 256 + wc * 32 + 4 * fq;
 #pragma unroll
-        for (int ai = 0; ai < 2; ++ai)
+        for (int ai = 0; ai < 2; ++ai) { if (ai == 1 && u.m192 && wr == 1) continue;
 #pragma unroll
             for (int m = 0; m < 4; ++m) {
-                const unsigned ro = (unsigned)(u.pm * 256 + wr * 64 + fr + ai * 128 + m * 16) * 1024u + (unsigned)c0;
+                const unsigned ro = (unsigned)(u.row0 + wr * 64 + fr + ai * 128 + m * 16) * 1024u + (unsigned)c0;
                 uint2 gp[4]; f32x4 tv[4];
 #pragma unroll
                 for (int g = 0; g < 4; ++g) { const unsigned o = ro + (g >> 1) * 128 + (g & 1) * 16;
@@ -266,7 +266,7 @@
                     r[2] += v[2] * bf2f((unsigned short)(gp[g].y & 0xffff)); r[3] += v[3] * bf2f((unsigned short)(gp[g].y >> 16));
                     if (j != 2) *(f32x4*)(tmp + o) = r;
                     else { uint2 pk; pk.x = pack2(r[0], r[1]); pk.y = pack2(r[2], r[3]); *(uint2*)(mg + o) = pk; } }
-            }
+            } }
     }
 };
 struct EpiMerge {
@@ -282,21 +282,39 @@
 struct EpiRes {
     float* x; const float* mod; int goff;
     __device__ __forceinline__ void operator()(const f32x4 (&acc)[2][2][4][2], const Unit& u, int wr, int wc, int fr, int fq) const {
-        const float* gsrc = mod + seq_group(u.pm * 256) * 6144 + goff;
         const int c0 = u.pn * 256 + wc * 32 + 4 * fq;
-        f32x4 gg[4];
-#pragma unroll
-        for (int g = 0; g < 4; ++g) gg[g] = *(const f32x4*)(gsrc + c0 + (g >> 1) * 128 + (g & 1) * 16);
-#pragma unroll
-        for (int ai = 0; ai < 2; ++ai)
-#pragma unroll
-            for (int mp = 0; mp < 2; ++mp) {
-                f32x4 xv[8];
-#pragma unroll
-                for (int k = 0; k < 8; ++k) { const int m = mp * 2 + (k >> 2), g = k & 3; xv[k] = *(const f32x4*)(x + ((unsigned)(u.pm * 256 + wr * 64 + fr + ai * 128 + m * 16) * 1024u + (unsigned)(c0 + (g >> 1) * 128 + (g & 1) * 16))); }
-#pragma unroll
-                for (int k = 0; k < 8; ++k) { const int m = mp * 2 + (k >> 2), g = k & 3; *(f32x4*)(x + ((unsigned)(u.pm * 256 + wr * 64 + fr + ai * 128 + m * 16) * 1024u + (unsigned)(c0 + (g >> 1) * 128 + (g & 1) * 16))) = xv[k] + gg[g] * acc[ai][g >> 1][m][g & 1]; }
-            }
+        const int sg0 = seq_group(u.row0), sg1 = seq_group(u.row0 + (u.m192 ? 191 : 255));
+        if (sg0 == sg1) {
+            const float* gsrc = mod + sg0 * 6144 + goff;
+            f32x4 gg[4];
+#pragma unroll
+            for (int g = 0; g < 4; ++g) gg[g] = *(const f32x4*)(gsrc + c0 + (g >> 1) * 128 + (g & 1) * 16);
+#pragma unroll
+            for (int ai = 0; ai < 2; ++ai) { if (ai == 1 && u.m192 && wr == 1) continue;
+#pragma unroll
+                for (int mp = 0; mp < 2; ++mp) {
+                    const unsigned ro = (unsigned)(u.row0 + wr * 64 + fr + ai * 128 + mp * 32) * 1024u + (unsigned)c0;
+                    f32x4 xv[8];
+#pragma unroll
+                    for (int k = 0; k < 8; ++k) { const int g = k & 3; xv[k] = *(const f32x4*)(x + (ro + (k >> 2) * 16384 + (g >> 1) * 128 + (g & 1) * 16)); }
+#pragma unroll
+                    for (int k = 0; k < 8; ++k) { const int g = k & 3, m = mp * 2 + (k >> 2); *(f32x4*)(x + (ro + (k >> 2) * 16384 + (g >> 1) * 128 + (g & 1) * 16)) = xv[k] + gg[g] * acc[ai][g >> 1][m][g & 1]; }
+                } }
+        } else {
+#pragma unroll
+            for (int ai = 0; ai < 2; ++ai) { if (ai == 1 && u.m192 && wr == 1) continue;
+#pragma unroll
+                for (int m = 0; m < 4; ++m) {
+                    const int row = u.row0 + wr * 64 + fr + ai * 128 + m * 16;
+                    const float* gsrc = mod + seq_group(row) * 6144 + goff + c0;
+                    const unsigned ro = (unsigned)row * 1024u + (unsigned)c0;
+                    f32x4 xv[4], gv[4];
+#pragma unroll
+                    for (int g = 0; g < 4; ++g) { xv[g] = *(const f32x4*)(x + (ro + (g >> 1) * 128 + (g & 1) * 16)); gv[g] = *(const f32x4*)(gsrc + (g >> 1) * 128 + (g & 1) * 16); }
+#pragma unroll
+                    for (int g = 0; g < 4; ++g) *(f32x4*)(x + (ro + (g >> 1) * 128 + (g & 1) * 16)) = xv[g] + gv[g] * acc[ai][g >> 1][m][g & 1];
+                } }
+        }
     }
 };
 struct EpiBf {
@@ -327,21 +345,24 @@
     }
 };
 
+struct WPtrs { const float *w_in, *w_branch, *lru_wa, *lru_wx, *pool_w, *w_out, *ffn_up, *ffn_down; unsigned char* ws; };
 struct TileDesc { const float* src; int lds_; bf16_t* dst; int ldd, k0, n0, perm; };
 __device__ __forceinline__ int swap45(int p) { return (p & ~48) | ((p & 16) << 1) | ((p & 32) >> 1); }
-__device__ __forceinline__ TileDesc weight_tile(const Params& P, int l, int t) {
+__device__ __forceinline__ TileDesc weight_tile(const WPtrs& P, int l, int t) {
     unsigned char* ws = P.ws; TileDesc d; int r = t; d.perm = 0;
     if (r < 1664) { d.src = P.w_in + (size_t)l * 1024 * 6656; d.lds_ = 6656; d.dst = (bf16_t*)(ws + OFF_WIN); d.ldd = 1024; d.k0 = (r / 104) * 64; d.n0 = (r % 104) * 64; d.perm = (d.n0 >= 1024 && d.n0 < 2304) ? 1 : 0; }
-    else if ((r -= 1664) < 768) { const int j = r / 256; r %= 256; d.src = P.w_branch + (size_t)(l * 3 + j) * 1024 * 1024; d.lds_ = 1024; d.dst = (bf16_t*)(ws + OFF_WBR) + (size_t)j * 1024 * 1024; d.ldd = 1024; d.k0 = (r / 16) * 64; d.n0 = (r % 16) * 64; }
-    else if ((r -= 768) < 128) { const int mat = r / 64; r %= 64; const int dh = r / 4; r %= 4;
+    else if ((r -= 1664) < 128) { const int mat = r / 64; r %= 64; const int dh = r / 4; r %= 4;
         d.src = (mat ? P.lru_wx : P.lru_wa) + (size_t)(l * 16 + dh) * 128 * 128; d.lds_ = 128; d.dst = (bf16_t*)(ws + OFF_GW) + (size_t)dh * 256 * 128 + (size_t)mat * 128 * 128; d.ldd = 128; d.k0 = (r / 2) * 64; d.n0 = (r % 2) * 64; }
     else if ((r -= 128) < 64) { const int g = r / 16; r %= 16; d.src = P.pool_w + (size_t)(l * 4 + g) * 256 * 256; d.lds_ = 256; d.dst = (bf16_t*)(ws + OFF_PW) + (size_t)g * 256 * 256; d.ldd = 256; d.k0 = (r / 4) * 64; d.n0 = (r % 4) * 64; }
-    else if ((r -= 64) < 256) { d.src = P.w_out + (size_t)l * 1024 * 1024; d.lds_ = 1024; d.dst = (bf16_t*)(ws + OFF_WOUT); d.ldd = 1024; d.k0 = (r / 16) * 64; d.n0 = (r % 16) * 64; }
+    else if ((r -= 64) < 768) { const int j = r / 256; r %= 256; d.src = P.w_branch + (size_t)(l * 3 + j) * 1024 * 1024; d.lds_ = 1024; d.dst = (bf16_t*)(ws + OFF_WBR) + (size_t)j * 1024 * 1024; d.ldd = 1024; d.k0 = (r / 16) * 64; d.n0 = (r % 16) * 64; }
+    else if ((r -= 768) < 256) { d.src = P.w_out + (size_t)l * 1024 * 1024; d.lds_ = 1024; d.dst = (bf16_t*)(ws + OFF_WOUT); d.ldd = 1024; d.k0 = (r / 16) * 64; d.n0 = (r % 16) * 64; }
     else if ((r -= 256) < 1408) { d.src = P.ffn_up + (size_t)l * 1024 * 5632; d.lds_ = 5632; d.dst = (bf16_t*)(ws + OFF_WUP); d.ldd = 1024; d.k0 = (r / 88) * 64; d.n0 = (r % 88) * 64; }
     else { r -= 1408; d.src = P.ffn_down + (size_t)l * 2816 * 1024; d.lds_ = 1024; d.dst = (bf16_t*)(ws + OFF_WDN); d.ldd = 2816; d.k0 = (r / 16) * 64; d.n0 = (r % 16) * 64; }
     return d;
 }
-__device__ void convert_weights(const Params& P, int l, LAS unsigned char* lds, int t_begin, int t_end, int first, int stride) {
+__device__ __noinline__ void convert_weights_(const float* p0, const float* p1, const float* p2, const float* p3, const float* p4, const float* p5, const float* p6, const float* p7, unsigned char* pws,
+                                              int l, LAS unsigned char* lds, int t_begin, int t_end, int first, int stride) {
+    const WPtrs P{p0, p1, p2, p3, p4, p5, p6, p7, pws};
     LAS bf16_t* sm = (LAS bf16_t*)lds;
     const int tid = otid();
     const int kk0 = tid >> 4, n4 = (tid & 15) * 4, nn = tid >> 3, ck = tid & 7;
@@ -363,6 +384,10 @@
         t = tn;
     }
     __syncthreads();
+}
+
+__device__ __forceinline__ void convert_weights(const Params& P, int l, LAS unsigned char* lds, int t_begin, int t_end, int first, int stride) {
+    convert_weights_(P.w_in, P.w_branch, P.lru_wa, P.lru_wx, P.pool_w, P.w_out, P.ffn_up, P.ffn_down, P.ws, l, lds, t_begin, t_end, first, stride);
 }
 
 __device__ void phase0(const Params& P, LAS unsigned char* lds) {
@@ -531,27 +556,29 @@
     const int ntiles = nwt + (lat ? 8 : 0);
     const float scale = 0.08838834764831845f;
     const int lkey = tid >> 3, lp = tid & 7;
-    bf16x8 pk1, pk2, pv0, pv1;
-    auto tile_load = [&](int ti) {
+    bf16x8 rk[2][2], rv[2][2];
+    auto tile_load = [&](int ti, bf16x8 (&k_)[2], bf16x8 (&v_)[2]) {
         const bf16_t* ksrc; const bf16_t* vsrc;
         if (ti < nwt) { const int k0 = wlo + ti * 64; ksrc = KB + (size_t)(row0 + k0) * 256 + kvh * 128; vsrc = VB + (size_t)(row0 + k0) * 256 + kvh * 128; }
         else { const int k0 = (ti - nwt) * 64; const size_t o_ = ((size_t)((l * 2 + bidx) * 512 + k0)) * 256 + kvh * 128; ksrc = CK + o_; vsrc = CV + o_; }
-        const bf16_t* kr = ksrc + (size_t)lkey * 256; pk1 = *(const bf16x8*)(kr + lp * 8); pk2 = *(const bf16x8*)(kr + (lp + 8) * 8);
-        pv0 = *(const bf16x8*)(vsrc + (size_t)lane * 256 + w * 8); pv1 = *(const bf16x8*)(vsrc + (size_t)lane * 256 + (w + 8) * 8); };
-    auto tile_store = [&](int b) {
+        const bf16_t* kr = ksrc + (size_t)lkey * 256; k_[0] = *(const bf16x8*)(kr + lp * 8); k_[1] = *(const bf16x8*)(kr + (lp + 8) * 8);
+        v_[0] = *(const bf16x8*)(vsrc + (size_t)lane * 256 + w * 8); v_[1] = *(const bf16x8*)(vsrc + (size_t)lane * 256 + (w + 8) * 8); };
+    auto tile_store = [&](int b, const bf16x8 (&k_)[2], const bf16x8 (&v_)[2]) {
         LAS unsigned char* kb_ = lds + b * ABUF; LAS unsigned char* vb_ = kb_ + VT_OFF;
-        *(LAS bf16x8*)(kb_ + lkey * 272 + lp * 16) = pk1; *(LAS bf16x8*)(kb_ + lkey * 272 + (lp + 8) * 16) = pk2;
-#pragma unroll
-        for (int e = 0; e < 8; ++e) { *(LAS bf16_t*)(vb_ + (w * 8 + e) * 144 + lane * 2) = (bf16_t)pv0[e]; *(LAS bf16_t*)(vb_ + ((w + 8) * 8 + e) * 144 + lane * 2) = (bf16_t)pv1[e]; } };
-    tile_load(0);
+        *(LAS bf16x8*)(kb_ + lkey * 272 + lp * 16) = k_[0]; *(LAS bf16x8*)(kb_ + lkey * 272 + (lp + 8) * 16) = k_[1];
+#pragma unroll
+        for (int e = 0; e < 8; ++e) { *(LAS bf16_t*)(vb_ + (w * 8 + e) * 144 + lane * 2) = (bf16_t)v_[0][e]; *(LAS bf16_t*)(vb_ + ((w + 8) * 8 + e) * 144 + lane * 2) = (bf16_t)v_[1][e]; } };
+    tile_load(0, rk[0], rv[0]);
+    tile_load(1, rk[1], rv[1]);
     __syncthreads();
-    tile_store(0);
-    if (ntiles > 1) tile_load(1);
+    tile_store(0, rk[0], rv[0]);
+    tile_load(2, rk[0], rv[0]);
+#pragma unroll 2
     for (int ti = 0; ti < ntiles; ++ti) {
         const bool win = ti < nwt; const int k0 = win ? wlo + ti * 64 : (ti - nwt) * 64;
         __syncthreads();
-        if (ti + 1 < ntiles) tile_store((ti + 1) & 1);
-        if (ti + 2 < ntiles) tile_load(ti + 2);
+        if ((ti & 1) == 0) { if (ti + 1 < ntiles) tile_store(1, rk[1], rv[1]); if (ti + 3 < ntiles) tile_load(ti + 3, rk[1], rv[1]); }
+        else { if (ti + 1 < ntiles) tile_store(0, rk[0], rv[0]); if (ti + 3 < ntiles) tile_load(ti + 3, rk[0], rv[0]); }
         LAS unsigned char* kb_ = lds + (ti & 1) * ABUF; LAS unsigned char* vb_ = kb_ + VT_OFF;
         f32x4 s[4];
 #pragma unroll
@@ -677,28 +704,29 @@
     const int tid = tid_, w = tid >> 6, lane = tid & 63, fr = lane & 15, fq = lane >> 4;
     const bool lat = s >= 32; const int T = lat ? 2048 : 256; const int row0 = lat ? MCTX + (s - 32) * 2048 : s * 256; const int t0 = cchunk * (NSC * 64);
     const bf16_t* XA = (const bf16_t*)(P.ws + OFF_XAQ);
-    __syncthreads();
+    constexpr int RUN = NSC * 2;
     {
-        const int ck = tid & 15, ch = h * 128 + ck * 8;
+        const int ck = tid & 15, ch = h * 128 + ck * 8, tr = (tid >> 4) * RUN;
         const float* cw = P.lru_conv + (size_t)l * 4096 + ch; const float* cb = P.lru_conv_b + l * 1024 + ch;
+        bf16x8 xr[RUN + 3];
+#pragma unroll
+        for (int i = 0; i < RUN + 3; ++i) { const int tt = t0 + tr + i - 2; xr[i] = (bf16x8){0, 0, 0, 0, 0, 0, 0, 0};
+            if (tt >= 0 && tt < T) xr[i] = *(const bf16x8*)(XA + (size_t)(row0 + tt) * 1024 + ch); }
         float wk[4][8], bk[8];
 #pragma unroll
         for (int e = 0; e < 8; ++e) { bk[e] = cb[e];
 #pragma unroll
             for (int k = 0; k < 4; ++k) wk[k][e] = cw[k * 1024 + e]; }
-#pragma unroll 2
-        for (int it = 0; it < 2 * NSC; ++it) {
-            const int t = (tid >> 4) + it * 32;
+        __syncthreads();
+#pragma unroll
+        for (int i = 0; i < RUN; ++i) {
             float a8[8];
 #pragma unroll
-            for (int e = 0; e < 8; ++e) a8[e] = bk[e];
-#pragma unroll
-            for (int k = 0; k < 4; ++k) { const int tt = t0 + t + k - 2;
-                if (tt >= 0 && tt < T) { const bf16x8 x = *(const bf16x8*)(XA + (size_t)(row0 + tt) * 1024 + ch);
-#pragma unroll
-                    for (int e = 0; e < 8; ++e) a8[e] += wk[k][e] * bf2f((unsigned short)x[e]); } }
+            for (int e = 0; e < 8; ++e) { a8[e] = bk[e];
+#pragma unroll
+                for (int k = 0; k < 4; ++k) a8[e] += wk[k][e] * bf2f((unsigned short)xr[i + k][e]); }
             u32x4 o; o.x = pack2(a8[0], a8[1]); o.y = pack2(a8[2], a8[3]); o.z = pack2(a8[4], a8[5]); o.w = pack2(a8[6], a8[7]);
-            *(LAS u32x4*)(lds + t * 272 + ck * 16) = o;
+            *(LAS u32x4*)(lds + (tr + i) * 272 + ck * 16) = o;
         }
     }
     __syncthreads();
@@ -713,7 +741,6 @@
             *(u32x4*)(YA + (size_t)(row0 + t0 + t) * 1024 + h * 128 + ck * 8) = v; }
     }
 }
-
 
 #define XB_TMO      128
 #define XB_XCNT(j)  (256  + 64 * (j))
@@ -798,12 +825,14 @@
     grid.sync();
     for (int l = 0; l < 2; ++l) {
         const float* mod = MOD + (size_t)l * 3 * 6144;
-        REPLOOP(0) convert_weights(P, l, lds, 0, (G > 192) ? 2624 : 4992, c, G);
+        const bool hide = (G == 256);
+        { const int te = hide ? (l == 0 ? 1856 : 0) : 4992; if (te > 0) convert_weights(P, l, lds, 0, te, c, G); }
         REPLOOP(1) norm_phase(X, P.norm1 + l * 1024, mod, 0, 1024, H);
         xcd_barrier_(xb.bar, xb.x, xb.st);
-        REPLOOP(2) { Sched S{(const char*)H, (const char*)(ws + OFF_WIN), 1024, 1024, 0, 48, 14, G, c};
+        REPLOOP(2) { Sched S{(const char*)H, (const char*)(ws + OFF_WIN), 1024, 1024, 0, 48, 14, G, c, 256};
           EpiIn E{(bf16_t*)(ws + OFF_XAQ), (bf16_t*)(ws + OFF_XC), (bf16_t*)(ws + OFF_KB), (bf16_t*)(ws + OFF_VB), P.out + OUT_K, P.out + OUT_V, (const float*)(ws + OFF_ROPE), l};
           gemm_phase(lds, S, 1024, E); }
+        if (hide && l == 0 && c >= 160) convert_weights(P, l, lds, 1856, 2624, c - 160, G - 160);
         xcd_barrier_(xb.bar, xb.x, xb.st);
         REPLOOP(3) pool_phase((const bf16_t*)(ws + OFF_XC), (bf16_t*)(ws + OFF_PL));
         for (int it = c; it < 1280; it += G) {
@@ -813,7 +842,7 @@
             else { REPLOOP(7) attn_unit(P, l, it - 768 + 256, lds); }
         }
         xcd_barrier_(xb.bar, xb.x, xb.st);
-        { Sched S{(const char*)(ws + OFF_PL), (const char*)(ws + OFF_PW), 1024, 256, 256, 48, 4, G, c};
+        { Sched S{(const char*)(ws + OFF_PL), (const char*)(ws + OFF_PW), 1024, 256, 256, 48, 4, G, c, 256};
           EpiPool E{(bf16_t*)(ws + OFF_XC), P.pool_scale + l * 1024};
           gemm_phase(lds, S, 256, E); }
 #ifndef NO_LRU
@@ -823,23 +852,24 @@
         REPLOOP(6) { MergeSched S{(const char*)ws, 1024, 1024, c};
           EpiMerge E{(bf16_t*)(ws + OFF_GT), P.b_gate + l * 3072, (float*)(ws + OFF_XAQ), (bf16_t*)(ws + OFF_PL)};
           gemm_phase(lds, S, 1024, E); }
-        if (G > 192 && c >= 192) convert_weights(P, l, lds, 2624, 4992, c - 192, G - 192);
+        if (hide && c >= 192) convert_weights(P, l, lds, 2624, 4992, c - 192, G - 192);
         xcd_barrier_(xb.bar, xb.x, xb.st);
-        { Sched S{(const char*)(ws + OFF_PL), (const char*)(ws + OFF_WOUT), 1024, 1024, 0, 48, 4, G, c};
+        { Sched S{(const char*)(ws + OFF_PL), (const char*)(ws + OFF_WOUT), 1024, 1024, 0, 64, 4, G, c, 192};
           EpiRes E{X, mod, 2048};
-          gemm_phase(lds, S, 1024, E); }
+          gemm_phase<EpiRes, Sched, true>(lds, S, 1024, E); }
         xcd_barrier_(xb.bar, xb.x, xb.st);
         norm_phase(X, P.norm2 + l * 1024, mod, 3072, 4096, H);
         xcd_barrier_(xb.bar, xb.x, xb.st);
-        REPLOOP(9) { Sched S{(const char*)H, (const char*)(ws + OFF_WUP), 1024, 1024, 0, 48, 22, G, c};
+        REPLOOP(9) { Sched S{(const char*)H, (const char*)(ws + OFF_WUP), 1024, 1024, 0, 48, 22, G, c, 256};
           EpiBf E{(bf16_t*)(ws + OFF_U), 5632};
           gemm_phase(lds, S, 1024, E); }
+        if (hide && l == 0 && c >= 32) convert_weights(P, l + 1, lds, 0, 2624, c - 32, G - 32);
         xcd_barrier_(xb.bar, xb.x, xb.st);
         REPLOOP(10) act_phase((const bf16_t*)(ws + OFF_U), (bf16_t*)(ws + OFF_ACT), P.ffn_conv + (size_t)l * 3 * 2816, P.ffn_conv_b + l * 2816);
         xcd_barrier_(xb.bar, xb.x, xb.st);
-        { Sched S{(const char*)(ws + OFF_ACT), (const char*)(ws + OFF_WDN), 2816, 2816, 0, 48, 4, G, c};
+        { Sched S{(const char*)(ws + OFF_ACT), (const char*)(ws + OFF_WDN), 2816, 2816, 0, 64, 4, G, c, 192};
           EpiRes E{X, mod, 5120};
-          gemm_phase(lds, S, 2816, E); }
+          gemm_phase<EpiRes, Sched, true>(lds, S, 2816, E); }
         xcd_barrier_(xb.bar, xb.x, xb.st);
     }
     final_norm_phase(X, P.final_norm);
```

Result: no change. 1.979 ms (-1.1%).
